# Performance work log

Hardware: AMD Instinct MI355X
Metric: run time of the kernel (lower is better)

The kernel has to match this reference:

```python
"""One inference step (prompt group + sample group) of a 2-layer hybrid recurrent decoder trunk.

Each layer (post-norm, DeepNorm residual scaling):
  z = x @ w_in (one combined input projection, columns split among all branches and gates)
  A: RG-LRU branch  (width-4 causal depthwise conv -> RG-LRU recurrence) * gelu(gate branch)
  B: short gated conv branch  B * conv_w3(C * h)
  C: S5 diagonal complex SSM (groups of 16 channels -> 64-dim complex state per group),
     Re(C state) + D u, then gelu + GLU
  each branch projected to D_MODEL, merged by per-channel sigmoid gates from z, then w_out
  x = LN(alpha*x + mixer(x));  x = LN(alpha*x + sqrelu_mlp(x))

Inputs:
  x_prompt (BATCH, SEQ, D_MODEL), x_sample (DEC_BATCH, DEC_SEQ, D_MODEL)
  state_lru_conv (DEPTH, DEC_BATCH, 3, LRU_WIDTH)   last 3 pre-conv rows of the RG-LRU branch
  state_lru_h    (DEPTH, DEC_BATCH, LRU_WIDTH)      RG-LRU hidden state
  state_sconv    (DEPTH, DEC_BATCH, 2, SC_WIDTH)    last 2 rows of C*h (short-conv input)
  state_ssm_re   (DEPTH, DEC_BATCH, SSM_GROUPS, SSM_STATE)  S5 state, real part
  state_ssm_im   (DEPTH, DEC_BATCH, SSM_GROUPS, SSM_STATE)  S5 state, imaginary part
  then the per-layer weights (leading DEPTH axis).
Outputs (tuple):
  y_prompt (BATCH, SEQ, D_MODEL), y_sample (DEC_BATCH, DEC_SEQ, D_MODEL),
  new_lru_conv_p (DEPTH, BATCH, 3, LRU_WIDTH), new_lru_h_p (DEPTH, BATCH, LRU_WIDTH),
  new_sconv_p (DEPTH, BATCH, 2, SC_WIDTH), new_ssm_re_p / new_ssm_im_p (DEPTH, BATCH, SSM_GROUPS, SSM_STATE),
  new_lru_conv_s (DEPTH, DEC_BATCH, 3, LRU_WIDTH), new_lru_h_s (DEPTH, DEC_BATCH, LRU_WIDTH),
  new_sconv_s (DEPTH, DEC_BATCH, 2, SC_WIDTH), new_ssm_re_s / new_ssm_im_s (DEPTH, DEC_BATCH, SSM_GROUPS, SSM_STATE)
"""
import math
import jax, jax.numpy as jnp
from jax import lax

D_MODEL = 1024
BATCH = 8
SEQ = 2048
DEPTH = 2
DEC_BATCH = 128
DEC_SEQ = 4

LRU_WIDTH = D_MODEL // 2
LRU_HEADS = 8
LRU_HEAD_DIM = LRU_WIDTH // LRU_HEADS
LRU_CONV = 4
LRU_C = 8.0
SC_WIDTH = D_MODEL // 2
SC_CONV = 3
SSM_WIDTH = D_MODEL // 2
SSM_GROUP = 16
SSM_GROUPS = SSM_WIDTH // SSM_GROUP
SSM_STATE = 64
N_BRANCH = 3
D_FF = 4 * D_MODEL
N_IN = 2 * LRU_WIDTH + 3 * SC_WIDTH + SSM_WIDTH + N_BRANCH * D_MODEL
SPLITS = [LRU_WIDTH, 2 * LRU_WIDTH, 2 * LRU_WIDTH + SC_WIDTH, 2 * LRU_WIDTH + 2 * SC_WIDTH,
          2 * LRU_WIDTH + 3 * SC_WIDTH, 2 * LRU_WIDTH + 3 * SC_WIDTH + SSM_WIDTH]
ALPHA = (2 * DEPTH) ** 0.25
BETA = (8 * DEPTH) ** -0.25
LN_EPS = 1e-5


F32 = jnp.float32


def layer_norm(x, g, b):
    xf = x.astype(F32)
    mu = jnp.mean(xf, axis=-1, keepdims=True)
    var = jnp.mean(jnp.square(xf - mu), axis=-1, keepdims=True)
    y = (xf - mu) * lax.rsqrt(var + LN_EPS) * g.astype(F32) + b.astype(F32)
    return y.astype(x.dtype)


def causal_conv(u, buf, w):
    K = w.shape[0]
    L = u.shape[1]
    up = jnp.concatenate([buf.astype(u.dtype), u], axis=1)
    out = up[:, 0:L] * w[0]
    for k in range(1, K):
        out = out + up[:, k:k + L] * w[k]
    return out, up[:, -(K - 1):]


def real_linear_scan(a, b, h0):
    def comb(e1, e2):
        a1, b1 = e1
        a2, b2 = e2
        return a1 * a2, a2 * b1 + b2
    A, B = lax.associative_scan(comb, (a, b), axis=1)
    h = A * h0[:, None] + B
    return h, h[:, -1]


def complex_linear_scan(a_re, a_im, b_re, b_im, h0_re, h0_im):
    def comb(e1, e2):
        ar1, ai1, br1, bi1 = e1
        ar2, ai2, br2, bi2 = e2
        return (ar2 * ar1 - ai2 * ai1, ar2 * ai1 + ai2 * ar1,
                ar2 * br1 - ai2 * bi1 + br2, ar2 * bi1 + ai2 * br1 + bi2)
    Ar, Ai, Br, Bi = lax.associative_scan(comb, (a_re, a_im, b_re, b_im), axis=1)
    h0r = h0_re[:, None]
    h0i = h0_im[:, None]
    h_re = Ar * h0r - Ai * h0i + Br
    h_im = Ar * h0i + Ai * h0r + Bi
    return h_re, h_im


def mixer(x, lru_conv_buf, lru_h, sc_buf, ssm_re, ssm_im, p):
    bsz, L, _ = x.shape
    dt_ = x.dtype
    z = x @ p["w_in"]
    xa, ya, sb, sc, sh, us, gl = jnp.split(z, SPLITS, axis=-1)

    xa_c, new_lru_conv = causal_conv(xa, lru_conv_buf, p["conv_a_w"])
    xa_c = xa_c + p["conv_a_b"]
    xh = xa_c.reshape(bsz, L, LRU_HEADS, LRU_HEAD_DIM)
    gx = jax.nn.sigmoid(jnp.einsum('blhi,hij->blhj', xh, p["gate_x_w"]).reshape(bsz, L, LRU_WIDTH) + p["gate_x_b"])
    ga = jax.nn.sigmoid(jnp.einsum('blhi,hij->blhj', xh, p["gate_a_w"]).reshape(bsz, L, LRU_WIDTH) + p["gate_a_b"])
    log_a = -LRU_C * ga.astype(F32) * jax.nn.softplus(-p["lru_lambda"].astype(F32))
    a = jnp.exp(log_a)
    bx = jnp.sqrt(-jnp.expm1(2.0 * log_a)) * (gx * xa_c).astype(F32)
    h, h_last = real_linear_scan(a, bx, lru_h.astype(F32))
    out_a = (h.astype(dt_) * jax.nn.gelu(ya)) @ p["proj_a"]

    u = sc * sh
    cu, new_sc = causal_conv(u, sc_buf, p["conv_b_w"])
    out_b = (sb * cu) @ p["proj_b"]

    a_re = p["ssm_a_re"].astype(F32)
    a_im = p["ssm_a_im"].astype(F32)
    step = jnp.exp(p["ssm_log_dt"].astype(F32))
    mag = jnp.exp(step * a_re)
    abar_re = mag * jnp.cos(step * a_im)
    abar_im = mag * jnp.sin(step * a_im)
    den = a_re * a_re + a_im * a_im
    nr = abar_re - 1.0
    ni = abar_im
    coef_re = (nr * a_re + ni * a_im) / den
    coef_im = (ni * a_re - nr * a_im) / den
    b_re = p["ssm_b_re"].astype(F32)
    b_im = p["ssm_b_im"].astype(F32)
    bbar_re = coef_re[..., None] * b_re - coef_im[..., None] * b_im
    bbar_im = coef_re[..., None] * b_im + coef_im[..., None] * b_re
    uf = us.astype(F32)
    ug = uf.reshape(bsz, L, SSM_GROUPS, SSM_GROUP)
    bu_re = jnp.einsum('blgc,gpc->blgp', ug, bbar_re)
    bu_im = jnp.einsum('blgc,gpc->blgp', ug, bbar_im)
    h_re, h_im = complex_linear_scan(jnp.broadcast_to(abar_re, bu_re.shape),
                                     jnp.broadcast_to(abar_im, bu_im.shape),
                                     bu_re, bu_im, ssm_re.astype(F32), ssm_im.astype(F32))
    y = (jnp.einsum('blgp,gcp->blgc', h_re, p["ssm_c_re"].astype(F32))
         - jnp.einsum('blgp,gcp->blgc', h_im, p["ssm_c_im"].astype(F32)))
    y = y.reshape(bsz, L, SSM_WIDTH) + p["ssm_d"].astype(F32) * uf
    zc = jax.nn.gelu(y).astype(dt_)
    out_c = (zc * jax.nn.sigmoid(zc @ p["glu_w"] + p["glu_b"])) @ p["proj_c"]

    g = jax.nn.sigmoid(gl).reshape(bsz, L, N_BRANCH, D_MODEL)
    m = g[:, :, 0] * out_a + g[:, :, 1] * out_b + g[:, :, 2] * out_c
    out = m @ p["w_out"]
    new_states = (new_lru_conv.astype(lru_conv_buf.dtype), h_last.astype(lru_h.dtype),
                  new_sc.astype(sc_buf.dtype), h_re[:, -1].astype(ssm_re.dtype),
                  h_im[:, -1].astype(ssm_im.dtype))
    return out, new_states


def trunk_layer(x, lru_conv_buf, lru_h, sc_buf, ssm_re, ssm_im, p):
    m, st = mixer(x, lru_conv_buf, lru_h, sc_buf, ssm_re, ssm_im, p)
    x = layer_norm(ALPHA * x + m, p["ln1_g"], p["ln1_b"])
    f = jnp.square(jax.nn.relu(x @ p["mlp_up"])) @ p["mlp_down"]
    x = layer_norm(ALPHA * x + f, p["ln2_g"], p["ln2_b"])
    return x, st


def setup_inputs(seed: int = 0) -> dict:
    key = jax.random.key(seed)
    ks = jax.random.split(key, 40)
    nrm = lambda k, s, sc: jax.random.normal(k, s, F32) * sc
    rad = jax.random.uniform(ks[12], (DEPTH, LRU_WIDTH), F32, 0.9, 0.999)
    n_idx = jnp.arange(SSM_STATE, dtype=F32)
    lo, hi = math.log(0.001), math.log(0.1)
    return {
        "x_prompt": nrm(ks[0], (BATCH, SEQ, D_MODEL), 1.0),
        "x_sample": nrm(ks[1], (DEC_BATCH, DEC_SEQ, D_MODEL), 1.0),
        "state_lru_conv": nrm(ks[2], (DEPTH, DEC_BATCH, LRU_CONV - 1, LRU_WIDTH), 1.0),
        "state_lru_h": nrm(ks[3], (DEPTH, DEC_BATCH, LRU_WIDTH), 0.5),
        "state_sconv": nrm(ks[4], (DEPTH, DEC_BATCH, SC_CONV - 1, SC_WIDTH), 0.5),
        "state_ssm_re": nrm(ks[5], (DEPTH, DEC_BATCH, SSM_GROUPS, SSM_STATE), 0.3),
        "state_ssm_im": nrm(ks[6], (DEPTH, DEC_BATCH, SSM_GROUPS, SSM_STATE), 0.3),
        "w_in": nrm(ks[7], (DEPTH, D_MODEL, N_IN), D_MODEL ** -0.5),
        "conv_a_w": nrm(ks[8], (DEPTH, LRU_CONV, LRU_WIDTH), LRU_CONV ** -0.5),
        "conv_a_b": nrm(ks[9], (DEPTH, LRU_WIDTH), 0.01),
        "gate_x_w": nrm(ks[10], (DEPTH, LRU_HEADS, LRU_HEAD_DIM, LRU_HEAD_DIM), LRU_HEAD_DIM ** -0.5),
        "gate_x_b": nrm(ks[11], (DEPTH, LRU_WIDTH), 0.01),
        "gate_a_w": nrm(ks[13], (DEPTH, LRU_HEADS, LRU_HEAD_DIM, LRU_HEAD_DIM), LRU_HEAD_DIM ** -0.5),
        "gate_a_b": nrm(ks[14], (DEPTH, LRU_WIDTH), 0.01),
        "lru_lambda": jnp.log(rad) - jnp.log1p(-rad),
        "conv_b_w": nrm(ks[15], (DEPTH, SC_CONV, SC_WIDTH), SC_CONV ** -0.5),
        "ssm_a_re": -0.5 + nrm(ks[16], (DEPTH, SSM_GROUPS, SSM_STATE), 0.01),
        "ssm_a_im": math.pi * n_idx + nrm(ks[17], (DEPTH, SSM_GROUPS, SSM_STATE), 0.01),
        "ssm_log_dt": lo + (hi - lo) * jax.random.uniform(ks[18], (DEPTH, SSM_GROUPS, SSM_STATE), F32),
        "ssm_b_re": nrm(ks[19], (DEPTH, SSM_GROUPS, SSM_STATE, SSM_GROUP), (2 * SSM_GROUP) ** -0.5),
        "ssm_b_im": nrm(ks[20], (DEPTH, SSM_GROUPS, SSM_STATE, SSM_GROUP), (2 * SSM_GROUP) ** -0.5),
        "ssm_c_re": nrm(ks[21], (DEPTH, SSM_GROUPS, SSM_GROUP, SSM_STATE), (2 * SSM_STATE) ** -0.5),
        "ssm_c_im": nrm(ks[22], (DEPTH, SSM_GROUPS, SSM_GROUP, SSM_STATE), (2 * SSM_STATE) ** -0.5),
        "ssm_d": nrm(ks[23], (DEPTH, SSM_WIDTH), 1.0),
        "glu_w": nrm(ks[24], (DEPTH, SSM_WIDTH, SSM_WIDTH), SSM_WIDTH ** -0.5),
        "glu_b": nrm(ks[25], (DEPTH, SSM_WIDTH), 0.01),
        "proj_a": nrm(ks[26], (DEPTH, LRU_WIDTH, D_MODEL), LRU_WIDTH ** -0.5),
        "proj_b": nrm(ks[27], (DEPTH, SC_WIDTH, D_MODEL), SC_WIDTH ** -0.5),
        "proj_c": nrm(ks[28], (DEPTH, SSM_WIDTH, D_MODEL), SSM_WIDTH ** -0.5),
        "w_out": nrm(ks[29], (DEPTH, D_MODEL, D_MODEL), BETA * D_MODEL ** -0.5),
        "ln1_g": 1.0 + nrm(ks[30], (DEPTH, D_MODEL), 0.01),
        "ln1_b": nrm(ks[31], (DEPTH, D_MODEL), 0.01),
        "mlp_up": nrm(ks[32], (DEPTH, D_MODEL, D_FF), D_MODEL ** -0.5),
        "mlp_down": nrm(ks[33], (DEPTH, D_FF, D_MODEL), BETA * D_FF ** -0.5),
        "ln2_g": 1.0 + nrm(ks[34], (DEPTH, D_MODEL), 0.01),
        "ln2_b": nrm(ks[35], (DEPTH, D_MODEL), 0.01),
    }


def reference(x_prompt, x_sample, state_lru_conv, state_lru_h, state_sconv, state_ssm_re, state_ssm_im,
              w_in, conv_a_w, conv_a_b, gate_x_w, gate_x_b, gate_a_w, gate_a_b, lru_lambda, conv_b_w,
              ssm_a_re, ssm_a_im, ssm_log_dt, ssm_b_re, ssm_b_im, ssm_c_re, ssm_c_im, ssm_d, glu_w, glu_b,
              proj_a, proj_b, proj_c, w_out, ln1_g, ln1_b, mlp_up, mlp_down, ln2_g, ln2_b):
    dt_ = x_prompt.dtype
    z_lru_conv = jnp.zeros((BATCH, LRU_CONV - 1, LRU_WIDTH), dt_)
    z_lru_h = jnp.zeros((BATCH, LRU_WIDTH), dt_)
    z_sconv = jnp.zeros((BATCH, SC_CONV - 1, SC_WIDTH), dt_)
    z_ssm = jnp.zeros((BATCH, SSM_GROUPS, SSM_STATE), dt_)

    yp, ys = x_prompt, x_sample
    sp = [[] for _ in range(5)]
    ss = [[] for _ in range(5)]
    for i in range(DEPTH):
        p = {
            "w_in": w_in[i], "conv_a_w": conv_a_w[i], "conv_a_b": conv_a_b[i],
            "gate_x_w": gate_x_w[i], "gate_x_b": gate_x_b[i], "gate_a_w": gate_a_w[i],
            "gate_a_b": gate_a_b[i], "lru_lambda": lru_lambda[i], "conv_b_w": conv_b_w[i],
            "ssm_a_re": ssm_a_re[i], "ssm_a_im": ssm_a_im[i], "ssm_log_dt": ssm_log_dt[i],
            "ssm_b_re": ssm_b_re[i], "ssm_b_im": ssm_b_im[i], "ssm_c_re": ssm_c_re[i],
            "ssm_c_im": ssm_c_im[i], "ssm_d": ssm_d[i], "glu_w": glu_w[i], "glu_b": glu_b[i],
            "proj_a": proj_a[i], "proj_b": proj_b[i], "proj_c": proj_c[i], "w_out": w_out[i],
            "ln1_g": ln1_g[i], "ln1_b": ln1_b[i], "mlp_up": mlp_up[i], "mlp_down": mlp_down[i],
            "ln2_g": ln2_g[i], "ln2_b": ln2_b[i],
        }
        yp, stp = trunk_layer(yp, z_lru_conv, z_lru_h, z_sconv, z_ssm, z_ssm, p)
        ys, sts = trunk_layer(ys, state_lru_conv[i], state_lru_h[i], state_sconv[i],
                              state_ssm_re[i], state_ssm_im[i], p)
        for j in range(5):
            sp[j].append(stp[j])
            ss[j].append(sts[j])
    new_lru_conv_p = jnp.stack(sp[0], 0)
    new_lru_h_p = jnp.stack(sp[1], 0)
    new_sconv_p = jnp.stack(sp[2], 0)
    new_ssm_re_p = jnp.stack(sp[3], 0)
    new_ssm_im_p = jnp.stack(sp[4], 0)
    new_lru_conv_s = jnp.stack(ss[0], 0)
    new_lru_h_s = jnp.stack(ss[1], 0)
    new_sconv_s = jnp.stack(ss[2], 0)
    new_ssm_re_s = jnp.stack(ss[3], 0)
    new_ssm_im_s = jnp.stack(ss[4], 0)
    return (yp, ys, new_lru_conv_p, new_lru_h_p, new_sconv_p, new_ssm_re_p, new_ssm_im_p,
            new_lru_conv_s, new_lru_h_s, new_sconv_s, new_ssm_re_s, new_ssm_im_s)
```

## Files before the change

### kernel.hip

```cpp
#include <hip/hip_runtime.h>
#include <hip/hip_cooperative_groups.h>
#include <cstdio>
namespace cg = cooperative_groups;
#define REP_GEMM 1
#define REP_G1 REP_GEMM
#define REP_GATE REP_GEMM
#define REP_Y REP_GEMM
#define REP_GLU REP_GEMM
#define REP_MERGE REP_GEMM
#define REP_UP REP_GEMM
#define REP_ELEM 1
#define REP_PREP REP_ELEM
#define REP_SG REP_ELEM
#define REP_CARRY REP_ELEM
#define REP_SAMPLE REP_ELEM
#define REP_LOCAL REP_ELEM
#define REP_LN2 REP_ELEM
#define DRY_CONV 0
#define DRY_APPLY 0
#define DRY_LN1 0
#define REP_SYNC 1
#define GSYNC() do { for (int _s = 0; _s < REP_SYNC; ++_s) { bar_n += (unsigned)G; gbar(bar_ctr, bar_n, wv_); } } while (0)

#define LAS __attribute__((address_space(3)))
typedef unsigned short bf16_t;
typedef short bf16x8 __attribute__((ext_vector_type(8)));
typedef float f32x4 __attribute__((ext_vector_type(4)));
typedef float f32x2 __attribute__((ext_vector_type(2)));
typedef unsigned u32x4 __attribute__((ext_vector_type(4)));
typedef unsigned u32x2 __attribute__((ext_vector_type(2)));

constexpr int MP = 16384, MS = 512, M = MP + MS, D = 1024, NIN = 6144, BW = 512, DFF = 4096;
constexpr int NTHR = 512;
constexpr float ALPHA = 1.41421356237f;
constexpr float LN_EPS = 1e-5f;

constexpr size_t S17 = (size_t)M * 512 * 2;
constexpr size_t OFF_WUP = 0;
constexpr size_t OFF_WDOWN = OFF_WUP + (size_t)4096 * 1024 * 2;
constexpr size_t OFF_R = OFF_WDOWN + (size_t)4096 * 1024 * 2;
constexpr size_t OFF_XB = OFF_R + 4 * S17;
constexpr size_t OFF_BIG = OFF_XB + 2 * S17;
constexpr size_t OFF_H = OFF_BIG;
constexpr size_t OFF_WIN = OFF_BIG;
constexpr size_t OFF_WP = OFF_WIN + (size_t)6144 * 1024 * 2;
constexpr size_t OFF_WGLU = OFF_WP + (size_t)3 * 1024 * 512 * 2;
constexpr size_t OFF_WOUT = OFF_WGLU + (size_t)512 * 512 * 2;
constexpr size_t OFF_WGATE = OFF_WOUT + (size_t)1024 * 1024 * 2;
constexpr size_t OFF_W1T = OFF_WGATE + (size_t)1024 * 512 * 2;
constexpr size_t OFF_WYT = OFF_W1T + (size_t)32 * 128 * 256 * 2;
constexpr size_t OFF_GL8 = OFF_WYT + (size_t)32 * 256 * 384 * 2;
constexpr size_t OFF_YA = OFF_GL8 + (size_t)M * 3072;
constexpr size_t OFF_APACK = OFF_YA + S17;
constexpr size_t OFF_S = OFF_APACK + (size_t)32 * 1024 * 384 * 2;
constexpr size_t OFF_MB = OFF_APACK;
constexpr size_t OFF_USS = OFF_S + (size_t)32 * 1024 * 128 * 4;
constexpr size_t OFF_CAR = OFF_USS + (size_t)512 * 512 * 2;
constexpr size_t OFF_BAR = OFF_CAR + (size_t)8 * 32 * 512 * 8;
constexpr size_t OFF_PD = OFF_BAR + 256;
constexpr size_t OFF_PW = OFF_GL8;
constexpr size_t PART_STRIDE = (size_t)MS * 1024;
constexpr size_t OFF_ZCS = OFF_PD + 3 * PART_STRIDE * 4;
constexpr size_t WS_END = OFF_ZCS + (size_t)MS * 512 * 2;
static_assert(OFF_PD >= OFF_H + (size_t)M * 4096 * 2, "down partials must not overlap h");
static_assert(WS_END <= (size_t)268435456, "workspace map exceeds 256 MiB");
static_assert(OFF_MB + (size_t)M * 1024 * 2 <= OFF_USS, "m overlay");
static_assert(OFF_H + (size_t)M * 4096 * 2 <= (size_t)268435456, "h overlay");

constexpr size_t O_Y = 0;
constexpr size_t O_LCP = (size_t)M * 1024;
constexpr size_t O_LHP = O_LCP + 2 * 8 * 3 * 512;
constexpr size_t O_SCP = O_LHP + 2 * 8 * 512;
constexpr size_t O_SRP = O_SCP + 2 * 8 * 2 * 512;
constexpr size_t O_SIP = O_SRP + 2 * 8 * 2048;
constexpr size_t O_LCS = O_SIP + 2 * 8 * 2048;
constexpr size_t O_LHS = O_LCS + 2 * 128 * 3 * 512;
constexpr size_t O_SCS = O_LHS + 2 * 128 * 512;
constexpr size_t O_SRS = O_SCS + 2 * 128 * 2 * 512;
constexpr size_t O_SIS = O_SRS + 2 * 128 * 2048;

struct Args { const float* in[36]; float* out; unsigned char* ws; };
typedef const __attribute__((address_space(4))) Args* AP;
__device__ __forceinline__ AP ld_args() {
#if defined(__HIP_DEVICE_COMPILE__)
    auto p = __builtin_amdgcn_kernarg_segment_ptr();
    asm volatile("" : "+s"(p));
    return (AP)p;
#else
    return nullptr;
#endif
}
enum { I_XP = 0, I_XS, I_SLC, I_SLH, I_SSC, I_SSR, I_SSI, I_WIN, I_CAW, I_CAB, I_GXW, I_GXB, I_GAW, I_GAB, I_LAM, I_CBW, I_SAR, I_SAI, I_SDT,
       I_SBR, I_SBI, I_SCR, I_SCI, I_SD, I_GLW, I_GLB, I_PA, I_PB, I_PC, I_WO, I_L1G, I_L1B, I_UP, I_DN, I_L2G, I_L2B };

__device__ __forceinline__ unsigned cvt_pk_bf16(float lo, float hi) { unsigned r; asm volatile("v_cvt_pk_bf16_f32 %0, %1, %2" : "=v"(r) : "v"(lo), "v"(hi)); return r; }
__device__ __forceinline__ bf16_t f2bf(float f) { return (bf16_t)(cvt_pk_bf16(f, 0.f) & 0xffffu); }
__device__ __forceinline__ float bf2f(unsigned short b) { return __uint_as_float(((unsigned)b) << 16); }
__device__ __forceinline__ float bflo(unsigned w) { return __uint_as_float(w << 16); }
__device__ __forceinline__ float bfhi(unsigned w) { return __uint_as_float(w & 0xffff0000u); }
__device__ __forceinline__ float sigm(float x) { return 1.0f / (1.0f + __expf(-x)); }
__device__ __forceinline__ float gelu_t(float x) { const float u = 0.7978845608f * (x + 0.044715f * x * x * x); return x / (1.0f + __expf(-2.0f * u)); }
__device__ __forceinline__ u32x4 pack8(const f32x4 a, const f32x4 b) { u32x4 w; w.x = cvt_pk_bf16(a[0], a[1]); w.y = cvt_pk_bf16(a[2], a[3]); w.z = cvt_pk_bf16(b[0], b[1]); w.w = cvt_pk_bf16(b[2], b[3]); return w; }
__device__ __forceinline__ void unpack8(const u32x4 w, float (&f)[8]) { f[0] = bflo(w.x); f[1] = bfhi(w.x); f[2] = bflo(w.y); f[3] = bfhi(w.y); f[4] = bflo(w.z); f[5] = bfhi(w.z); f[6] = bflo(w.w); f[7] = bfhi(w.w); }

__device__ __forceinline__ int otid(const int wv_) { int t = wv_ * 64 + (int)__builtin_amdgcn_mbcnt_hi(~0u, __builtin_amdgcn_mbcnt_lo(~0u, 0u)); asm volatile("" : "+v"(t)); return t; }

__device__ __forceinline__ void gbar(unsigned* ctr, unsigned target, const int wv_) {
    asm volatile("s_waitcnt vmcnt(0)" ::: "memory");
    __syncthreads();
    if (otid(wv_) == 0) {
        __builtin_amdgcn_fence(__ATOMIC_RELEASE, "agent");
        asm volatile("s_waitcnt vmcnt(0)" ::: "memory");
        __hip_atomic_fetch_add(ctr, 1u, __ATOMIC_RELAXED, __HIP_MEMORY_SCOPE_AGENT);
        while (__hip_atomic_load(ctr, __ATOMIC_RELAXED, __HIP_MEMORY_SCOPE_AGENT) < target) __builtin_amdgcn_s_sleep(1);
        __builtin_amdgcn_fence(__ATOMIC_ACQUIRE, "agent");
        asm volatile("s_waitcnt vmcnt(0)" ::: "memory");
    }
    __syncthreads();
}

constexpr int BM = 256, BK = 64, HALF = 128, HTB = HALF * BK * 2, STAGE_BYTES = 8 * HTB;
__device__ __forceinline__ int lds_byte(int r, int c) { const int st = (r >> 4) * 2 + (c >> 5), rr = r & 15, cc = c & 31, ob = rr * 64 + cc * 2; return st * 1024 + (ob ^ (((ob >> 9) & 1) << 5)); }
__device__ __forceinline__ void stage_rc(int b, int& R, int& C) { const int st = b / 1024, sb = b % 1024, swz = sb ^ (((sb >> 9) & 1) << 5); R = (st >> 1) * 16 + swz / 64; C = (st & 1) * 32 + (swz % 64) / 2; }
__device__ __forceinline__ int perm32(int rho) { const int n = rho >> 4, i = rho & 15; return 8 * (i >> 2) + 4 * n + (i & 3); }
struct Unit { int pm, pn, z; };
__device__ __forceinline__ void tile_map(int L, int nM, int nN, int& pm, int& pn) {
    const int nwg = nM * nN; int wgid = L;
    { const int q = nwg / 8, r = nwg % 8, xcd = wgid % 8, off = wgid / 8; wgid = (xcd < r ? xcd * (q + 1) : r * (q + 1) + (xcd - r) * q) + off; }
    const int nig = 8 * nN, gid = wgid / nig, fm = gid * 8, gsz = (nM - fm) < 8 ? (nM - fm) : 8;
    pm = fm + ((wgid % nig) % gsz); pn = (wgid % nig) / gsz;
}

template <class P>
__device__ __forceinline__ void gemm_phase(LAS unsigned char* lds, const P& p, const int wv_) {
    const int tid = otid(wv_), wid = __builtin_amdgcn_readfirstlane(tid >> 6), lane = tid & 63, wr = wid >> 2, wc = wid & 3, fr = lane & 15, fq = lane >> 4;
    unsigned voffA[2], voffB[2];
#pragma unroll
    for (int i = 0; i < 2; ++i) { int R, C; stage_rc(tid * 16 + i * 8192, R, C); const int Rb = P::PERM ? ((R & ~31) + perm32(R & 31)) : R;
        voffA[i] = (unsigned)(R * p.lda + C) * 2u; voffB[i] = (unsigned)(Rb * p.ldb + C) * 2u; }
    const size_t kstep = (size_t)(BK * 2);
    const size_t hA = (size_t)HALF * p.lda * 2, hB = (size_t)HALF * p.ldb * 2;
    const unsigned ldsw = (unsigned)wid * 1024u;
    const int aoff = lds_byte(wr * 64 + fr, fq * 8), boff = lds_byte(wc * 32 + fr, fq * 8);
#define PG8_SA(b, h) (((b) * 2 + (h)) * HTB)
#define PG8_SB(b, h) ((4 + (b) * 2 + (h)) * HTB)
#define PG8_STAGE(bufoff, gbase, voff) do { _Pragma("unroll") for (int _i = 0; _i < 2; ++_i) \
        __builtin_amdgcn_global_load_lds((const unsigned*)((const char*)(gbase) + (voff)[_i]), (LAS unsigned*)(lds + (bufoff) + ldsw + _i * 8192), 16, 0, 0); } while (0)
#define PG8_LDA(dst, b, h) do { _Pragma("unroll") for (int m = 0; m < 4; ++m) _Pragma("unroll") for (int k = 0; k < 2; ++k) dst[m][k] = *(const LAS bf16x8*)(lds + PG8_SA(b, h) + aoff + m * 2048 + k * 1024); } while (0)
#define PG8_LDB(dst, b, h) do { _Pragma("unroll") for (int n = 0; n < 2; ++n) _Pragma("unroll") for (int k = 0; k < 2; ++k) dst[n][k] = *(const LAS bf16x8*)(lds + PG8_SB(b, h) + boff + n * 2048 + k * 1024); } while (0)
#define PG8_MMA(ai, bj, At, Bt) do { __builtin_amdgcn_s_setprio(1); _Pragma("unroll") for (int m = 0; m < 4; ++m) _Pragma("unroll") for (int n = 0; n < 2; ++n) _Pragma("unroll") for (int k = 0; k < 2; ++k) \
        acc[ai][bj][m][n] = __builtin_amdgcn_mfma_f32_16x16x32_bf16(Bt[n][k], At[m][k], acc[ai][bj][m][n], 0, 0, 0); __builtin_amdgcn_s_setprio(0); } while (0)
#define PG8_WAIT_V(n) asm volatile("s_waitcnt vmcnt(" #n ")" ::: "memory")
#define PG8_WAIT_L(n) asm volatile("s_waitcnt lgkmcnt(" #n ")" ::: "memory")
#define PG8_BAR __builtin_amdgcn_s_barrier()
#define PG8_SCHED __builtin_amdgcn_sched_barrier(0)
    Unit cur, nxt; int ui = 0;
    if (!p.next(0, cur)) return;
    f32x4 acc[2][2][4][2];
#pragma unroll
    for (int a = 0; a < 2; ++a)
#pragma unroll
        for (int b = 0; b < 2; ++b)
#pragma unroll
            for (int m = 0; m < 4; ++m)
#pragma unroll
                for (int n = 0; n < 2; ++n) acc[a][b][m][n] = (f32x4){0.f, 0.f, 0.f, 0.f};
    bf16x8 At[4][2], B0[2][2], B1[2][2];
    const char* cA = p.aptr(cur); const char* cB = p.bptr(cur);
    PG8_STAGE(PG8_SB(0, 0), cB, voffB); PG8_STAGE(PG8_SA(0, 0), cA, voffA); PG8_STAGE(PG8_SB(0, 1), cB + hB, voffB); PG8_STAGE(PG8_SA(0, 1), cA + hA, voffA);
    if (wr == 1) PG8_BAR;
    PG8_WAIT_V(4); PG8_BAR;
    PG8_STAGE(PG8_SB(1, 0), cB + kstep, voffB); PG8_STAGE(PG8_SA(1, 0), cA + kstep, voffA); PG8_STAGE(PG8_SB(1, 1), cB + hB + kstep, voffB);
    PG8_WAIT_V(6); PG8_BAR;
    for (;;) {
        const bool has_next = p.next(ui + 1, nxt);
        const int nt = p.nt(cur);
        const char* nA = has_next ? p.aptr(nxt) : cA; const char* nB = has_next ? p.bptr(nxt) : cB;
        for (int t = 0; t < nt; t += 2) {
            const bool last = (t == nt - 2);
            const char* a1 = cA + (size_t)(t + 1) * kstep;
            const char* a2 = last ? nA : cA + (size_t)(t + 2) * kstep; const char* b2 = last ? nB : cB + (size_t)(t + 2) * kstep;
            const char* a3 = a2 + kstep; const char* b3 = b2 + kstep;
            PG8_LDB(B0, 0, 0); PG8_SCHED; PG8_LDA(At, 0, 0); PG8_STAGE(PG8_SA(1, 1), a1 + hA, voffA);
            PG8_WAIT_L(8); PG8_BAR; PG8_WAIT_L(0); PG8_MMA(0, 0, At, B0); PG8_BAR; PG8_SCHED;
            PG8_LDB(B1, 0, 1); PG8_STAGE(PG8_SB(0, 0), b2, voffB);
            PG8_BAR; PG8_WAIT_L(0); PG8_MMA(0, 1, At, B1); PG8_BAR;
            PG8_LDA(At, 0, 1); PG8_STAGE(PG8_SA(0, 0), a2, voffA);
            PG8_BAR; PG8_WAIT_L(0); PG8_MMA(1, 0, At, B0); PG8_BAR; PG8_SCHED;
            PG8_STAGE(PG8_SB(0, 1), b2 + hB, voffB);
            PG8_WAIT_V(6); PG8_BAR; PG8_MMA(1, 1, At, B1); PG8_BAR;
            PG8_LDB(B0, 1, 0); PG8_SCHED; PG8_LDA(At, 1, 0); PG8_STAGE(PG8_SA(0, 1), a2 + hA, voffA);
            PG8_WAIT_L(8); PG8_BAR; PG8_WAIT_L(0); PG8_MMA(0, 0, At, B0); PG8_BAR; PG8_SCHED;
            PG8_LDB(B1, 1, 1); PG8_STAGE(PG8_SB(1, 0), b3, voffB);
            PG8_BAR; PG8_WAIT_L(0); PG8_MMA(0, 1, At, B1); PG8_BAR;
            PG8_LDA(At, 1, 1); PG8_STAGE(PG8_SA(1, 0), a3, voffA);
            PG8_BAR; PG8_WAIT_L(0); PG8_MMA(1, 0, At, B0); PG8_BAR; PG8_SCHED;
            PG8_STAGE(PG8_SB(1, 1), b3 + hB, voffB);
            PG8_WAIT_V(6); PG8_BAR; PG8_MMA(1, 1, At, B1); PG8_BAR;
        }
        Unit eu = cur;
        asm volatile("" : "+s"(eu.pm), "+s"(eu.pn), "+s"(eu.z));
        const bool rst = p.epi(acc, eu, wr, wc, fr, fq);
        if (!has_next) break;
        if (rst) {
#pragma unroll
            for (int a = 0; a < 2; ++a)
#pragma unroll
                for (int b = 0; b < 2; ++b)
#pragma unroll
                    for (int m = 0; m < 4; ++m)
#pragma unroll
                        for (int n = 0; n < 2; ++n) acc[a][b][m][n] = (f32x4){0.f, 0.f, 0.f, 0.f};
        }
        cur = nxt; cA = nA; cB = nB; ++ui;
    }
    PG8_WAIT_V(0);
    if (wr == 0) PG8_BAR;
    PG8_BAR;
#undef PG8_SA
#undef PG8_SB
#undef PG8_STAGE
#undef PG8_LDA
#undef PG8_LDB
#undef PG8_MMA
#undef PG8_WAIT_V
#undef PG8_WAIT_L
#undef PG8_BAR
#undef PG8_SCHED
}
typedef f32x4 Acc[2][2][4][2];

struct PG1 {
    __device__ __forceinline__ int nt(const Unit&) const { return K / BK; }
    static constexpr bool PERM = true;
    int K, lda, ldb, G, c;
    const bf16_t* A; const bf16_t* Bt;
    bf16_t *xa, *ya, *sb, *sc, *sh, *apack, *uss; unsigned char* gl8;
    __device__ __forceinline__ bool next(int i, Unit& u) const { const long L = (long)i * G + c; if (L >= 66 * 24) return false; tile_map((int)L, 66, 24, u.pm, u.pn); u.z = 0; return true; }
    __device__ __forceinline__ const char* aptr(const Unit& u) const { return (const char*)A + (size_t)u.pm * 256 * 1024 * 2; }
    __device__ __forceinline__ const char* bptr(const Unit& u) const { return (const char*)Bt + (size_t)u.pn * 256 * 1024 * 2; }
    __device__ __forceinline__ bool epi(Acc& acc, const Unit& u, int wr, int wc, int fr, int fq) const {
        const int pn = u.pn;
        if (pn < 10) {
            const int b = pn >> 1; bf16_t* base = b == 0 ? xa : b == 1 ? ya : b == 2 ? sb : b == 3 ? sc : sh;
#pragma unroll
            for (int ai = 0; ai < 2; ++ai)
#pragma unroll
                for (int m = 0; m < 4; ++m) { const size_t r = (size_t)u.pm * 256 + ai * 128 + wr * 64 + m * 16 + fr;
#pragma unroll
                    for (int bj = 0; bj < 2; ++bj) { const int col = (pn & 1) * 256 + bj * 128 + wc * 32 + 8 * fq;
                        *(u32x4*)(base + r * 512 + col) = pack8(acc[ai][bj][m][0], acc[ai][bj][m][1]); } }
        } else if (pn < 12) {
#pragma unroll
            for (int ai = 0; ai < 2; ++ai)
#pragma unroll
                for (int m = 0; m < 4; ++m) { const int r = u.pm * 256 + ai * 128 + wr * 64 + m * 16 + fr;
#pragma unroll
                    for (int bj = 0; bj < 2; ++bj) { const int cc = (pn - 10) * 256 + bj * 128 + wc * 32 + 8 * fq;
                        bf16_t* dst = (u.pm < 64) ? apack + ((size_t)((cc >> 4) * 1024 + (r >> 4)) * 384 + 128 + (r & 15) * 16 + (cc & 15)) : uss + (size_t)(r - MP) * 512 + cc;
                        *(u32x4*)dst = pack8(acc[ai][bj][m][0], acc[ai][bj][m][1]); } }
        } else {
#pragma unroll
            for (int ai = 0; ai < 2; ++ai)
#pragma unroll
                for (int m = 0; m < 4; ++m) { const size_t r = (size_t)u.pm * 256 + ai * 128 + wr * 64 + m * 16 + fr;
#pragma unroll
                    for (int bj = 0; bj < 2; ++bj) { const int col = (pn - 12) * 256 + bj * 128 + wc * 32 + 8 * fq;
                        unsigned q[8];
#pragma unroll
                        for (int n = 0; n < 2; ++n)
#pragma unroll
                            for (int j = 0; j < 4; ++j) { int v = (int)(sigm(acc[ai][bj][m][n][j]) * 256.0f); v = v < 0 ? 0 : (v > 255 ? 255 : v); q[n * 4 + j] = (unsigned)v; }
                        u32x2 w; w.x = q[0] | (q[1] << 8) | (q[2] << 16) | (q[3] << 24); w.y = q[4] | (q[5] << 8) | (q[6] << 16) | (q[7] << 24);
                        *(u32x2*)(gl8 + r * 3072 + col) = w; } }
        }
        return true;
    }
};

struct PGate {
    __device__ __forceinline__ int nt(const Unit&) const { return K / BK; }
    static constexpr bool PERM = false;
    int K, lda, ldb, G, c;
    const bf16_t* A; const bf16_t* Bt;
    const float *gxb, *gab, *lam; float* aout; bf16_t* bxout;
    __device__ __forceinline__ bool next(int i, Unit& u) const { const long L = (long)i * G + c; if (L >= 66 * 4) return false; tile_map((int)L, 66, 4, u.pm, u.pn); u.z = 0; return true; }
    __device__ __forceinline__ const char* aptr(const Unit& u) const { return (const char*)A + (size_t)u.pm * 256 * 512 * 2; }
    __device__ __forceinline__ const char* bptr(const Unit& u) const { return (const char*)Bt + (size_t)u.pn * 256 * 512 * 2; }
    __device__ __forceinline__ bool epi(Acc& acc, const Unit& u, int wr, int wc, int fr, int fq) const {
#pragma unroll
        for (int n = 0; n < 2; ++n) {
            const int ch0 = u.pn * 128 + wc * 32 + n * 16 + 4 * fq;
            const f32x4 bx4 = *(const f32x4*)(gxb + ch0), ba4 = *(const f32x4*)(gab + ch0), lm4 = *(const f32x4*)(lam + ch0);
            f32x4 kk;
#pragma unroll
            for (int j = 0; j < 4; ++j) kk[j] = -8.0f * log1pf(expf(-lm4[j]));
#pragma unroll
            for (int ai = 0; ai < 2; ++ai)
#pragma unroll
                for (int m = 0; m < 4; ++m) { const size_t r = (size_t)u.pm * 256 + ai * 128 + wr * 64 + m * 16 + fr;
                    const u32x2 xw = *(const u32x2*)(A + r * 512 + ch0);
                    const float xc[4] = {bflo(xw.x), bfhi(xw.x), bflo(xw.y), bfhi(xw.y)};
                    f32x4 av; float bv[4];
#pragma unroll
                    for (int j = 0; j < 4; ++j) { const float gx = sigm(acc[ai][0][m][n][j] + bx4[j]), ga = sigm(acc[ai][1][m][n][j] + ba4[j]);
                        const float la = kk[j] * ga; av[j] = __expf(la); bv[j] = __builtin_amdgcn_sqrtf(fmaxf(1.0f - av[j] * av[j], 0.f)) * gx * xc[j]; }
                    *(f32x4*)(aout + r * 512 + ch0) = av;
                    u32x2 w; w.x = cvt_pk_bf16(bv[0], bv[1]); w.y = cvt_pk_bf16(bv[2], bv[3]);
                    *(u32x2*)(bxout + r * 512 + ch0) = w; }
        }
        return true;
    }
};

struct PY {
    __device__ __forceinline__ int nt(const Unit&) const { return K / BK; }
    static constexpr bool PERM = true;
    int K, lda, ldb, G, c;
    const bf16_t* apack; const bf16_t* wyt; const float* dvec; bf16_t* zc;
    __device__ __forceinline__ bool next(int i, Unit& u) const { const long L = (long)i * G + c; if (L >= 128) return false; u.pm = (int)L; u.pn = (int)L >> 2; u.z = 0; return true; }
    __device__ __forceinline__ const char* aptr(const Unit& u) const { return (const char*)apack + (size_t)u.pm * 256 * 384 * 2; }
    __device__ __forceinline__ const char* bptr(const Unit& u) const { return (const char*)wyt + (size_t)u.pn * 256 * 384 * 2; }
    __device__ __forceinline__ bool epi(Acc& acc, const Unit& u, int wr, int wc, int fr, int fq) const {
        const int g = u.pn;
#pragma unroll
        for (int bj = 0; bj < 2; ++bj) {
            const int n0 = bj * 128 + wc * 32 + 8 * fq, ti = n0 >> 4, c0 = n0 & 15;
            const f32x4 d0 = *(const f32x4*)(dvec + g * 16 + c0), d1 = *(const f32x4*)(dvec + g * 16 + c0 + 4);
#pragma unroll
            for (int ai = 0; ai < 2; ++ai)
#pragma unroll
                for (int m = 0; m < 4; ++m) { const int rr = (u.pm & 3) * 256 + ai * 128 + wr * 64 + m * 16 + fr;
                    const u32x4 uw = *(const u32x4*)(apack + ((size_t)(g * 1024 + rr) * 384 + 128 + n0));
                    float uf[8]; unpack8(uw, uf);
                    f32x4 y0, y1;
#pragma unroll
                    for (int j = 0; j < 4; ++j) { y0[j] = gelu_t(acc[ai][bj][m][0][j] + d0[j] * uf[j]); y1[j] = gelu_t(acc[ai][bj][m][1][j] + d1[j] * uf[4 + j]); }
                    const size_t tok = (size_t)(rr >> 7) * 2048 + (rr & 127) * 16 + ti;
                    *(u32x4*)(zc + tok * 512 + g * 16 + c0) = pack8(y0, y1); }
        }
        return true;
    }
};

struct PGlu {
    __device__ __forceinline__ int nt(const Unit&) const { return K / BK; }
    static constexpr bool PERM = true;
    int K, lda, ldb, G, c, sample;
    const bf16_t* A; const bf16_t* As; const bf16_t* Bt; const float* bias; bf16_t* out;
    __device__ __forceinline__ bool next(int i, Unit& u) const {
        if (sample) { const int j = c - 128; if (i != 0 || j < 0 || j >= 4) return false; u.pm = 64 + (j >> 1); u.pn = j & 1; u.z = 0; return true; }
        const long L = (long)i * G + c; if (L >= 64 * 2) return false; tile_map((int)L, 64, 2, u.pm, u.pn); u.z = 0; return true; }
    __device__ __forceinline__ const bf16_t* arow0(const Unit& u) const { return u.pm < 64 ? A + (size_t)u.pm * 256 * 512 : As + (size_t)(u.pm - 64) * 256 * 512; }
    __device__ __forceinline__ const char* aptr(const Unit& u) const { return (const char*)arow0(u); }
    __device__ __forceinline__ const char* bptr(const Unit& u) const { return (const char*)Bt + (size_t)u.pn * 256 * 512 * 2; }
    __device__ __forceinline__ bool epi(Acc& acc, const Unit& u, int wr, int wc, int fr, int fq) const {
        const bf16_t* zsrc = arow0(u);
#pragma unroll
        for (int bj = 0; bj < 2; ++bj) {
            const int col = u.pn * 256 + bj * 128 + wc * 32 + 8 * fq;
            const f32x4 b0 = *(const f32x4*)(bias + col), b1 = *(const f32x4*)(bias + col + 4);
#pragma unroll
            for (int ai = 0; ai < 2; ++ai)
#pragma unroll
                for (int m = 0; m < 4; ++m) { const int rl = ai * 128 + wr * 64 + m * 16 + fr; const size_t r = (size_t)u.pm * 256 + rl;
                    const u32x4 zw = *(const u32x4*)(zsrc + (size_t)rl * 512 + col); float zf[8]; unpack8(zw, zf);
                    f32x4 y0, y1;
#pragma unroll
                    for (int j = 0; j < 4; ++j) { y0[j] = zf[j] * sigm(acc[ai][bj][m][0][j] + b0[j]); y1[j] = zf[4 + j] * sigm(acc[ai][bj][m][1][j] + b1[j]); }
                    *(u32x4*)(out + r * 512 + col) = pack8(y0, y1); }
        }
        return true;
    }
};

struct PMerge {
    __device__ __forceinline__ int nt(const Unit&) const { return K / BK; }
    static constexpr bool PERM = true;
    int K, lda, ldb, G, c, sample;
    const bf16_t* a0; const bf16_t* wp; const unsigned char* gl8; bf16_t* mb;
    __device__ __forceinline__ bool next(int i, Unit& u) const { const int ti = i / 3;
        if (sample) { const int j = c - (G - 8); if (ti != 0 || j < 0) return false; u.pm = 64 + (j >> 2); u.pn = j & 3; u.z = i; return true; }
        const long L = (long)ti * G + c; if (L >= 64 * 4) return false; tile_map((int)L, 64, 4, u.pm, u.pn); u.z = i - ti * 3; return true; }
    __device__ __forceinline__ const char* aptr(const Unit& u) const { const size_t off = (u.z == 2) ? (OFF_XB + S17 - OFF_R) : (size_t)u.z * S17; return (const char*)a0 + off + (size_t)u.pm * 256 * 512 * 2; }
    __device__ __forceinline__ const char* bptr(const Unit& u) const { return (const char*)wp + ((size_t)u.z * 1024 + (size_t)u.pn * 256) * 512 * 2; }
    __device__ __forceinline__ bool epi(Acc& acc, const Unit& u, int wr, int wc, int fr, int fq) const {
        const int br = u.z;
#pragma unroll
        for (int ai = 0; ai < 2; ++ai)
#pragma unroll
            for (int m = 0; m < 4; ++m) { const size_t r = (size_t)u.pm * 256 + ai * 128 + wr * 64 + m * 16 + fr;
#pragma unroll
                for (int bj = 0; bj < 2; ++bj) { const int col = u.pn * 256 + bj * 128 + wc * 32 + 8 * fq;
                    const u32x2 qc = *(const u32x2*)(gl8 + r * 3072 + br * 1024 + col);
                    if (br < 2) {
                        const u32x2 qn = *(const u32x2*)(gl8 + r * 3072 + (br + 1) * 1024 + col);
#pragma unroll
                        for (int j = 0; j < 4; ++j) {
                            const float gc0 = (float)((qc.x >> (8 * j)) & 255u) + 0.5f, gn0 = (float)((qn.x >> (8 * j)) & 255u) + 0.5f;
                            const float gc1 = (float)((qc.y >> (8 * j)) & 255u) + 0.5f, gn1 = (float)((qn.y >> (8 * j)) & 255u) + 0.5f;
                            acc[ai][bj][m][0][j] *= gc0 / gn0; acc[ai][bj][m][1][j] *= gc1 / gn1; }
                    } else {
                        f32x4 y0, y1;
#pragma unroll
                        for (int j = 0; j < 4; ++j) {
                            y0[j] = acc[ai][bj][m][0][j] * (((float)((qc.x >> (8 * j)) & 255u) + 0.5f) * (1.0f / 256.0f));
                            y1[j] = acc[ai][bj][m][1][j] * (((float)((qc.y >> (8 * j)) & 255u) + 0.5f) * (1.0f / 256.0f)); }
                        *(u32x4*)(mb + r * 1024 + col) = pack8(y0, y1);
                    } } }
        return br == 2;
    }
};

struct PWout {
    static constexpr bool PERM = false;
    int K, lda, ldb, G, c;
    const bf16_t* A; const bf16_t* Bt; const float* xp; const float* xs; float* R; float* part;
    __device__ __forceinline__ int nt(const Unit& u) const { return u.z < 0 ? 16 : 4; }
    __device__ __forceinline__ bool next(int i, Unit& u) const {
        const int nP = c < 256 ? (256 - c + G - 1) / G : 0;
        if (i < nP) { tile_map(i * G + c, 64, 4, u.pm, u.pn); u.z = -1; return true; }
        const int j = (i - nP) * G + c; if (j >= 32) return false;
        u.pm = 64 + (j >> 4); u.pn = (j >> 2) & 3; u.z = j & 3; return true; }
    __device__ __forceinline__ const char* aptr(const Unit& u) const { return (const char*)A + (size_t)u.pm * 256 * 1024 * 2 + (u.z < 0 ? 0 : u.z * 512); }
    __device__ __forceinline__ const char* bptr(const Unit& u) const { return (const char*)Bt + (size_t)u.pn * 256 * 1024 * 2 + (u.z < 0 ? 0 : u.z * 512); }
    __device__ __forceinline__ bool epi(Acc& acc, const Unit& u, int wr, int wc, int fr, int fq) const {
        const float* xsrc = (u.pm < 64) ? xp + (size_t)u.pm * 256 * 1024 : xs + (size_t)(u.pm - 64) * 256 * 1024;
#pragma unroll
        for (int ai = 0; ai < 2; ++ai)
#pragma unroll
            for (int m = 0; m < 4; ++m) { const int rl = ai * 128 + wr * 64 + m * 16 + fr; const size_t r = (size_t)u.pm * 256 + rl;
#pragma unroll
                for (int bj = 0; bj < 2; ++bj)
#pragma unroll
                    for (int n = 0; n < 2; ++n) { const int col = u.pn * 256 + bj * 128 + wc * 32 + n * 16 + 4 * fq;
                        float* pp = R + r * 1024 + col;
                        if (u.z <= 0) { const f32x4 xv = *(const f32x4*)(xsrc + (size_t)rl * 1024 + col); *(f32x4*)pp = xv * ALPHA + acc[ai][bj][m][n]; }
                        else *(f32x4*)(part + (size_t)(u.z - 1) * PART_STRIDE + (r - MP) * 1024 + col) = acc[ai][bj][m][n]; } }
        return true;
    }
};

struct PUp {
    __device__ __forceinline__ int nt(const Unit&) const { return K / BK; }
    static constexpr bool PERM = true;
    int K, lda, ldb, G, c;
    const bf16_t* A; const bf16_t* Bt; bf16_t* h;
    __device__ __forceinline__ bool next(int i, Unit& u) const { const long L = (long)i * G + c; if (L >= 66 * 16) return false; tile_map((int)L, 66, 16, u.pm, u.pn); u.z = 0; return true; }
    __device__ __forceinline__ const char* aptr(const Unit& u) const { return (const char*)A + (size_t)u.pm * 256 * 1024 * 2; }
    __device__ __forceinline__ const char* bptr(const Unit& u) const { return (const char*)Bt + (size_t)u.pn * 256 * 1024 * 2; }
    __device__ __forceinline__ bool epi(Acc& acc, const Unit& u, int wr, int wc, int fr, int fq) const {
#pragma unroll
        for (int ai = 0; ai < 2; ++ai)
#pragma unroll
            for (int m = 0; m < 4; ++m) { const size_t r = (size_t)u.pm * 256 + ai * 128 + wr * 64 + m * 16 + fr;
#pragma unroll
                for (int bj = 0; bj < 2; ++bj) { const int col = u.pn * 256 + bj * 128 + wc * 32 + 8 * fq;
                    f32x4 y0, y1;
#pragma unroll
                    for (int j = 0; j < 4; ++j) { const float v0 = fmaxf(acc[ai][bj][m][0][j], 0.f), v1 = fmaxf(acc[ai][bj][m][1][j], 0.f); y0[j] = v0 * v0; y1[j] = v1 * v1; }
                    *(u32x4*)(h + r * 4096 + col) = pack8(y0, y1); } }
        return true;
    }
};

struct PDown {
    static constexpr bool PERM = false;
    int K, lda, ldb, G, c;
    const bf16_t* A; const bf16_t* Bt; float* R; float* part;
    __device__ __forceinline__ int nt(const Unit& u) const { return u.z < 0 ? 64 : 16; }
    __device__ __forceinline__ bool next(int i, Unit& u) const {
        const int nP = c < 256 ? (256 - c + G - 1) / G : 0;
        if (i < nP) { tile_map(i * G + c, 64, 4, u.pm, u.pn); u.z = -1; return true; }
        const int j = (i - nP) * G + c; if (j >= 32) return false;
        u.pm = 64 + (j >> 4); u.pn = (j >> 2) & 3; u.z = j & 3; return true; }
    __device__ __forceinline__ const char* aptr(const Unit& u) const { return (const char*)A + (size_t)u.pm * 256 * 4096 * 2 + (u.z < 0 ? 0 : u.z * 2048); }
    __device__ __forceinline__ const char* bptr(const Unit& u) const { return (const char*)Bt + (size_t)u.pn * 256 * 4096 * 2 + (u.z < 0 ? 0 : u.z * 2048); }
    __device__ __forceinline__ bool epi(Acc& acc, const Unit& u, int wr, int wc, int fr, int fq) const {
#pragma unroll
        for (int ai = 0; ai < 2; ++ai)
#pragma unroll
            for (int m = 0; m < 4; ++m) { const size_t r = (size_t)u.pm * 256 + ai * 128 + wr * 64 + m * 16 + fr;
#pragma unroll
                for (int bj = 0; bj < 2; ++bj)
#pragma unroll
                    for (int n = 0; n < 2; ++n) { const int col = u.pn * 256 + bj * 128 + wc * 32 + n * 16 + 4 * fq;
                        float* pp = R + r * 1024 + col;
                        if (u.z <= 0) { const f32x4 xv = *(const f32x4*)pp; *(f32x4*)pp = xv + acc[ai][bj][m][n]; }
                        else *(f32x4*)(part + (size_t)(u.z - 1) * PART_STRIDE + (r - MP) * 1024 + col) = acc[ai][bj][m][n]; } }
        return true;
    }
};

__device__ __forceinline__ void tconv_tile4(const float* W, bf16_t* Wt, int K, int N, int tk, int tn4, float* sm, const int wv_) {
    const int tid = otid(wv_), r = tid >> 3, c8 = (tid & 7) * 8;
    const float* src = W + (size_t)(tk * 64 + r) * N + tn4 * 256 + c8;
    f32x4 v[4][2];
#pragma unroll
    for (int q = 0; q < 4; ++q) { v[q][0] = *(const f32x4*)(src + q * 64); v[q][1] = *(const f32x4*)(src + q * 64 + 4); }
#pragma unroll
    for (int q = 0; q < 4; ++q)
#pragma unroll
        for (int j = 0; j < 4; ++j) { sm[q * 4160 + r * 65 + c8 + j] = v[q][0][j]; sm[q * 4160 + r * 65 + c8 + 4 + j] = v[q][1][j]; }
    __syncthreads();
    const int n = tid >> 3, k8 = (tid & 7) * 8;
#pragma unroll
    for (int q = 0; q < 4; ++q) { const float* t = sm + q * 4160;
        u32x4 w;
        w.x = cvt_pk_bf16(t[(k8 + 0) * 65 + n], t[(k8 + 1) * 65 + n]); w.y = cvt_pk_bf16(t[(k8 + 2) * 65 + n], t[(k8 + 3) * 65 + n]);
        w.z = cvt_pk_bf16(t[(k8 + 4) * 65 + n], t[(k8 + 5) * 65 + n]); w.w = cvt_pk_bf16(t[(k8 + 6) * 65 + n], t[(k8 + 7) * 65 + n]);
        *(u32x4*)(Wt + (size_t)(tn4 * 256 + q * 64 + n) * K + tk * 64 + k8) = w; }
    __syncthreads();
}

__device__ __forceinline__ void abar_pow(const float* are, const float* aim, const float* ldt, int sp, float e, float& pr, float& pi) {
    const float step = expf(ldt[sp]); const float x = e * step * are[sp], th = e * step * aim[sp];
    float s, c; sincosf(th, &s, &c); const float mg = expf(x); pr = mg * c; pi = mg * s;
}
__device__ __forceinline__ void ssm_coef(const float* are, const float* aim, const float* ldt, int sp, float& cr, float& ci) {
    const float step = expf(ldt[sp]); const float ar = are[sp], ai = aim[sp];
    const float x = step * ar, th = step * ai;
    float s, c; sincosf(th, &s, &c); const float em1 = expm1f(x); const float sh = sinf(0.5f * th);
    const float nr = em1 * c - 2.0f * sh * sh, ni = (em1 + 1.0f) * s;
    const float den = ar * ar + ai * ai;
    cr = (nr * ar + ni * ai) / den; ci = (ni * ar - nr * ai) / den;
}

__device__ __forceinline__ void prep_layer(AP a, int layer, float* sm, const int wv_) {
    unsigned char* ws = a->ws;
    const int G = gridDim.x;
    for (int t = blockIdx.x; t < 1072; t += G) {
        const float* W; bf16_t* Wt; int K, N, tt;
        if (t < 384) { tt = t; W = a->in[I_WIN] + (size_t)layer * 1024 * 6144; Wt = (bf16_t*)(ws + OFF_WIN); K = 1024; N = 6144; }
        else if (t < 480) { const int j = (t - 384) / 32; tt = (t - 384) % 32; W = a->in[I_PA + j] + (size_t)layer * 512 * 1024; Wt = (bf16_t*)(ws + OFF_WP) + (size_t)j * 1024 * 512; K = 512; N = 1024; }
        else if (t < 496) { tt = t - 480; W = a->in[I_GLW] + (size_t)layer * 512 * 512; Wt = (bf16_t*)(ws + OFF_WGLU); K = 512; N = 512; }
        else if (t < 560) { tt = t - 496; W = a->in[I_WO] + (size_t)layer * 1024 * 1024; Wt = (bf16_t*)(ws + OFF_WOUT); K = 1024; N = 1024; }
        else if (t < 816) { tt = t - 560; W = a->in[I_UP] + (size_t)layer * 1024 * 4096; Wt = (bf16_t*)(ws + OFF_WUP); K = 1024; N = 4096; }
        else { tt = t - 816; W = a->in[I_DN] + (size_t)layer * 4096 * 1024; Wt = (bf16_t*)(ws + OFF_WDOWN); K = 4096; N = 1024; }
        const int ntn = N / 256; tconv_tile4(W, Wt, K, N, tt / ntn, tt % ntn, sm, wv_);
    }
    const int gt = blockIdx.x * NTHR + otid(wv_), GT = G * NTHR;
    {
        bf16_t* wg = (bf16_t*)(ws + OFF_WGATE);
        for (int idx = gt; idx < 1024 * 64; idx += GT) {
            const int n = idx >> 6, k0 = (idx & 63) * 8; const int pn = n >> 8, bj = (n >> 7) & 1, ch = pn * 128 + (n & 127), hd = ch >> 6, j = ch & 63;
            u32x4 w = (u32x4){0u, 0u, 0u, 0u};
            if ((k0 >> 6) == hd) { const float* src = a->in[bj ? I_GAW : I_GXW] + (size_t)layer * 8 * 64 * 64 + (size_t)hd * 4096 + (size_t)(k0 & 63) * 64 + j;
                w.x = cvt_pk_bf16(src[0], src[64]); w.y = cvt_pk_bf16(src[128], src[192]); w.z = cvt_pk_bf16(src[256], src[320]); w.w = cvt_pk_bf16(src[384], src[448]); }
            *(u32x4*)(wg + (size_t)n * 512 + k0) = w;
        }
    }
    const float* are = a->in[I_SAR] + layer * 2048; const float* aim = a->in[I_SAI] + layer * 2048; const float* ldt = a->in[I_SDT] + layer * 2048;
    const float* bre = a->in[I_SBR] + layer * 32768; const float* bim = a->in[I_SBI] + layer * 32768;
    const float* cre = a->in[I_SCR] + layer * 32768; const float* cim = a->in[I_SCI] + layer * 32768;
    {
        bf16_t* w1 = (bf16_t*)(ws + OFF_W1T);
        for (int idx = gt; idx < 32 * 128 * 32; idx += GT) {
            const int g = idx >> 12, n = (idx >> 5) & 127, k0 = (idx & 31) * 8, j = k0 >> 4, c0 = k0 & 15, p = n & 63, part = n >> 6, sp = g * 64 + p;
            float pr, pi, cr, ci; abar_pow(are, aim, ldt, sp, (float)(15 - j), pr, pi); ssm_coef(are, aim, ldt, sp, cr, ci);
            const float qr = pr * cr - pi * ci, qi = pr * ci + pi * cr;
            float o[8];
#pragma unroll
            for (int q = 0; q < 8; ++q) { const float br = bre[sp * 16 + c0 + q], bi = bim[sp * 16 + c0 + q]; o[q] = part ? (qr * bi + qi * br) : (qr * br - qi * bi); }
            u32x4 w; w.x = cvt_pk_bf16(o[0], o[1]); w.y = cvt_pk_bf16(o[2], o[3]); w.z = cvt_pk_bf16(o[4], o[5]); w.w = cvt_pk_bf16(o[6], o[7]);
            *(u32x4*)(w1 + ((size_t)(g * 128 + n) * 256 + k0)) = w;
        }
    }
    {
        bf16_t* wy = (bf16_t*)(ws + OFF_WYT);
        for (int idx = gt; idx < 32 * 256 * 16; idx += GT) {
            const int g = idx >> 12, n = (idx >> 4) & 255, k0 = (idx & 15) * 8, i = n >> 4, c = n & 15, part = k0 >> 6, p0 = k0 & 63;
            float o[8];
#pragma unroll
            for (int q = 0; q < 8; ++q) { const int p = p0 + q, sp = g * 64 + p; float pr, pi; abar_pow(are, aim, ldt, sp, (float)(i + 1), pr, pi);
                const float xr = cre[(g * 16 + c) * 64 + p], xi = cim[(g * 16 + c) * 64 + p];
                o[q] = part ? -(xr * pi + xi * pr) : (xr * pr - xi * pi); }
            u32x4 w; w.x = cvt_pk_bf16(o[0], o[1]); w.y = cvt_pk_bf16(o[2], o[3]); w.z = cvt_pk_bf16(o[4], o[5]); w.w = cvt_pk_bf16(o[6], o[7]);
            *(u32x4*)(wy + ((size_t)(g * 256 + n) * 384 + k0)) = w;
        }
        for (int idx = gt; idx < 32 * 256 * 4; idx += GT) {
            const int pq = idx & 3, c2 = (idx >> 2) & 15, c = (idx >> 6) & 15, g = idx >> 10;
            float km[16];
#pragma unroll
            for (int d = 0; d < 16; ++d) km[d] = 0.f;
            for (int pp = 0; pp < 16; ++pp) { const int p = pq * 16 + pp, sp = g * 64 + p; float ar, ai, cr, ci; abar_pow(are, aim, ldt, sp, 1.0f, ar, ai); ssm_coef(are, aim, ldt, sp, cr, ci);
                const float br = bre[sp * 16 + c2], bi = bim[sp * 16 + c2];
                const float bbr = cr * br - ci * bi, bbi = cr * bi + ci * br;
                const float xr = cre[(g * 16 + c) * 64 + p], xi = cim[(g * 16 + c) * 64 + p];
                float tr = xr * bbr - xi * bbi, ti = xr * bbi + xi * bbr;
#pragma unroll
                for (int d = 0; d < 16; ++d) { km[d] += tr; const float nr = tr * ar - ti * ai, ni = tr * ai + ti * ar; tr = nr; ti = ni; } }
#pragma unroll
            for (int d = 0; d < 16; ++d) { km[d] += __shfl_xor(km[d], 1); km[d] += __shfl_xor(km[d], 2); }
#pragma unroll
            for (int d = 0; d < 16; ++d) if ((d & 3) == pq) { const bf16_t kb = f2bf(km[d]);
                for (int i = d; i < 16; ++i) wy[(size_t)(g * 256 + i * 16 + c) * 384 + 128 + (i - d) * 16 + c2] = kb;
                if (d > 0) for (int i = 0; i < 16 - d; ++i) wy[(size_t)(g * 256 + i * 16 + c) * 384 + 128 + (i + d) * 16 + c2] = (bf16_t)0; }
        }
    }
}

__device__ __forceinline__ void prep_x(AP a, const int wv_) {
    bf16_t* xb = (bf16_t*)(a->ws + OFF_XB);
    const int gt = blockIdx.x * NTHR + otid(wv_), GT = gridDim.x * NTHR;
    for (int idx = gt; idx < M * 128; idx += GT) {
        const size_t e = (size_t)idx * 8; const float* src = e < (size_t)MP * 1024 ? a->in[I_XP] + e : a->in[I_XS] + (e - (size_t)MP * 1024);
        const f32x4 v0 = *(const f32x4*)src, v1 = *(const f32x4*)(src + 4);
        *(u32x4*)(xb + e) = pack8(v0, v1);
    }
}

__device__ __forceinline__ void conv_phase(AP a, int layer, bf16_t* bin_out, const int wv_) {
    unsigned char* ws = a->ws;
    const bf16_t* xa = (const bf16_t*)(ws + OFF_R); bf16_t* sb = (bf16_t*)(ws + OFF_R + S17);
    const bf16_t* sc = (const bf16_t*)(ws + OFF_R + 2 * S17); const bf16_t* sh = (const bf16_t*)(ws + OFF_R + 3 * S17);
    bf16_t* xac = (bf16_t*)(ws + OFF_XB);
    const float* caw = a->in[I_CAW] + layer * 4 * 512; const float* cab = a->in[I_CAB] + layer * 512; const float* cbw = a->in[I_CBW] + layer * 3 * 512;
    const int gt = blockIdx.x * NTHR + otid(wv_), GT = gridDim.x * NTHR;
    for (int idx = gt; idx < (2048 + 128) * 64; idx += GT) {
        const int seg = idx >> 6, c0 = (idx & 63) * 8;
        const bool prompt = seg < 2048;
        int row0, nrows;
        float x0[8], x1[8], x2[8], u1[8], u2[8];
        if (prompt) { row0 = seg * 8; nrows = 8; const bool first = (seg & 255) == 0;
            if (first) {
#pragma unroll
                for (int j = 0; j < 8; ++j) { x0[j] = 0.f; x1[j] = 0.f; x2[j] = 0.f; u1[j] = 0.f; u2[j] = 0.f; }
            } else {
                unpack8(*(const u32x4*)(xa + (size_t)(row0 - 3) * 512 + c0), x0); unpack8(*(const u32x4*)(xa + (size_t)(row0 - 2) * 512 + c0), x1); unpack8(*(const u32x4*)(xa + (size_t)(row0 - 1) * 512 + c0), x2);
                float s1[8], s2[8];
                unpack8(*(const u32x4*)(sc + (size_t)(row0 - 2) * 512 + c0), u1); unpack8(*(const u32x4*)(sh + (size_t)(row0 - 2) * 512 + c0), s1);
                unpack8(*(const u32x4*)(sc + (size_t)(row0 - 1) * 512 + c0), u2); unpack8(*(const u32x4*)(sh + (size_t)(row0 - 1) * 512 + c0), s2);
#pragma unroll
                for (int j = 0; j < 8; ++j) { u1[j] *= s1[j]; u2[j] *= s2[j]; }
            }
        } else { const int b = seg - 2048; row0 = MP + b * 4; nrows = 4;
            const float* lc = a->in[I_SLC] + ((size_t)(layer * 128 + b) * 3) * 512 + c0; const float* scs = a->in[I_SSC] + ((size_t)(layer * 128 + b) * 2) * 512 + c0;
#pragma unroll
            for (int j = 0; j < 8; ++j) { x0[j] = lc[j]; x1[j] = lc[512 + j]; x2[j] = lc[1024 + j]; u1[j] = scs[j]; u2[j] = scs[512 + j]; }
        }
        float w0[8], w1[8], w2[8], w3[8], wb[8], v0[8], v1[8], v2[8];
#pragma unroll
        for (int j = 0; j < 8; ++j) { w0[j] = caw[c0 + j]; w1[j] = caw[512 + c0 + j]; w2[j] = caw[1024 + c0 + j]; w3[j] = caw[1536 + c0 + j]; wb[j] = cab[c0 + j];
            v0[j] = cbw[c0 + j]; v1[j] = cbw[512 + c0 + j]; v2[j] = cbw[1024 + c0 + j]; }
        for (int t0 = 0; t0 < nrows; t0 += 2) {
            u32x4 lx[2], lc[2], lh[2], lb[2];
#pragma unroll
            for (int k = 0; k < 2; ++k) { const size_t off = (size_t)(row0 + t0 + k) * 512 + c0;
                lx[k] = *(const u32x4*)(xa + off); lc[k] = *(const u32x4*)(sc + off); lh[k] = *(const u32x4*)(sh + off); lb[k] = *(const u32x4*)(sb + off); }
#pragma unroll
            for (int k = 0; k < 2; ++k) { const size_t off = (size_t)(row0 + t0 + k) * 512 + c0;
                float xv[8], scv[8], shv[8], sbv[8];
                unpack8(lx[k], xv); unpack8(lc[k], scv); unpack8(lh[k], shv); unpack8(lb[k], sbv);
                f32x4 o0, o1, q0, q1;
#pragma unroll
                for (int j = 0; j < 8; ++j) {
                    const float o = w0[j] * x0[j] + w1[j] * x1[j] + w2[j] * x2[j] + w3[j] * xv[j] + wb[j];
                    const float uu = scv[j] * shv[j]; const float cu = v0[j] * u1[j] + v1[j] * u2[j] + v2[j] * uu; const float bi = sbv[j] * cu;
                    if (j < 4) { o0[j] = o; q0[j] = bi; } else { o1[j - 4] = o; q1[j - 4] = bi; }
                    x0[j] = x1[j]; x1[j] = x2[j]; x2[j] = xv[j]; u1[j] = u2[j]; u2[j] = uu;
                }
                *(u32x4*)(xac + off) = pack8(o0, o1);
                *(u32x4*)(bin_out + off) = pack8(q0, q1); }
        }
        if (prompt) { if ((seg & 255) == 255) { const int b = seg >> 8;
                float* o1 = a->out + O_LCP + ((size_t)(layer * 8 + b) * 3) * 512 + c0; float* o2 = a->out + O_SCP + ((size_t)(layer * 8 + b) * 2) * 512 + c0;
#pragma unroll
                for (int j = 0; j < 8; ++j) { o1[j] = x0[j]; o1[512 + j] = x1[j]; o1[1024 + j] = x2[j]; o2[j] = u1[j]; o2[512 + j] = u2[j]; } }
        } else { const int b = seg - 2048;
            float* o1 = a->out + O_LCS + ((size_t)(layer * 128 + b) * 3) * 512 + c0; float* o2 = a->out + O_SCS + ((size_t)(layer * 128 + b) * 2) * 512 + c0;
#pragma unroll
            for (int j = 0; j < 8; ++j) { o1[j] = x0[j]; o1[512 + j] = x1[j]; o1[1024 + j] = x2[j]; o2[j] = u1[j]; o2[512 + j] = u2[j]; }
        }
    }
}

__device__ __forceinline__ void ssm_s_gemm(AP a, const int wv_) {
    const bf16_t* apack = (const bf16_t*)(a->ws + OFF_APACK); const bf16_t* w1 = (const bf16_t*)(a->ws + OFF_W1T); float* S = (float*)(a->ws + OFF_S);
    const int tid_ = otid(wv_); const int lane = tid_ & 63, wv = blockIdx.x * 8 + (tid_ >> 6), NW = gridDim.x * 8;
    const int lr = lane & 15, kq = lane >> 4;
    for (int t = wv; t < 1024; t += NW) {
        const int g = t >> 5, rt = (t >> 1) & 15, ct = t & 1;
        f32x4 acc[4][4];
#pragma unroll
        for (int i = 0; i < 4; ++i)
#pragma unroll
            for (int j = 0; j < 4; ++j) acc[i][j] = (f32x4){0.f, 0.f, 0.f, 0.f};
        const bf16_t* ab = apack + ((size_t)(g * 1024 + rt * 64 + lr) * 384 + 128 + kq * 8);
        const bf16_t* bb = w1 + ((size_t)(g * 128 + ct * 64 + lr) * 256 + kq * 8);
#pragma unroll 2
        for (int ks = 0; ks < 8; ++ks) {
            bf16x8 af[4], bf[4];
#pragma unroll
            for (int i = 0; i < 4; ++i) { af[i] = *(const bf16x8*)(ab + (size_t)i * 16 * 384 + ks * 32); bf[i] = *(const bf16x8*)(bb + (size_t)i * 16 * 256 + ks * 32); }
#pragma unroll
            for (int i = 0; i < 4; ++i)
#pragma unroll
                for (int j = 0; j < 4; ++j) acc[i][j] = __builtin_amdgcn_mfma_f32_16x16x32_bf16(af[i], bf[j], acc[i][j], 0, 0, 0);
        }
#pragma unroll
        for (int i = 0; i < 4; ++i)
#pragma unroll
            for (int j = 0; j < 4; ++j)
#pragma unroll
                for (int q = 0; q < 4; ++q) S[(size_t)(g * 1024 + rt * 64 + i * 16 + kq * 4 + q) * 128 + ct * 64 + j * 16 + lr] = acc[i][j][q];
    }
}

__device__ __forceinline__ void ssm_carry(AP a, int layer, float* sm, const int wv_) {
    bf16_t* apack = (bf16_t*)(a->ws + OFF_APACK); const float* S = (const float*)(a->ws + OFF_S);
    const int tid = otid(wv_), p = tid & 63, seg = tid >> 6;
    for (int pair = blockIdx.x; pair < 256; pair += gridDim.x) {
        const int b = pair >> 5, g = pair & 31, sp = g * 64 + p;
        float ar, ai, Ar, Ai;
        abar_pow(a->in[I_SAR] + layer * 2048, a->in[I_SAI] + layer * 2048, a->in[I_SDT] + layer * 2048, sp, 16.0f, ar, ai);
        abar_pow(a->in[I_SAR] + layer * 2048, a->in[I_SAI] + layer * 2048, a->in[I_SDT] + layer * 2048, sp, 256.0f, Ar, Ai);
        const size_t rbase = (size_t)g * 1024 + b * 128 + seg * 16;
        float sr[16], si[16];
#pragma unroll
        for (int j = 0; j < 16; ++j) { sr[j] = S[(rbase + j) * 128 + p]; si[j] = S[(rbase + j) * 128 + 64 + p]; }
        float hr = 0.f, hi = 0.f;
#pragma unroll
        for (int j = 0; j < 16; ++j) { const float nr = ar * hr - ai * hi + sr[j], ni = ar * hi + ai * hr + si[j]; sr[j] = hr; si[j] = hi; hr = nr; hi = ni; }
        sm[seg * 128 + p] = hr; sm[seg * 128 + 64 + p] = hi;
        __syncthreads();
        float cr = 0.f, ci = 0.f;
        for (int s2 = 0; s2 < seg; ++s2) { const float er = sm[s2 * 128 + p], ei = sm[s2 * 128 + 64 + p]; const float nr = Ar * cr - Ai * ci + er, ni = Ar * ci + Ai * cr + ei; cr = nr; ci = ni; }
        if (seg == 7) { const float fr_ = Ar * cr - Ai * ci + hr, fi_ = Ar * ci + Ai * cr + hi;
            a->out[O_SRP + (size_t)(layer * 8 + b) * 2048 + sp] = fr_; a->out[O_SIP + (size_t)(layer * 8 + b) * 2048 + sp] = fi_; }
#pragma unroll
        for (int j = 0; j < 16; ++j) { apack[(rbase + j) * 384 + p] = f2bf(sr[j] + cr); apack[(rbase + j) * 384 + 64 + p] = f2bf(si[j] + ci);
            const float nr = ar * cr - ai * ci, ni = ar * ci + ai * cr; cr = nr; ci = ni; }
        __syncthreads();
    }
}

__device__ __forceinline__ void ssm_sample(AP a, int layer, int wv, int NW, const int wv_) {
    const bf16_t* uss = (const bf16_t*)(a->ws + OFF_USS); bf16_t* zc = (bf16_t*)(a->ws + OFF_ZCS);
    const float* are = a->in[I_SAR] + layer * 2048; const float* aim = a->in[I_SAI] + layer * 2048; const float* ldt = a->in[I_SDT] + layer * 2048;
    const float* bre = a->in[I_SBR] + layer * 32768; const float* bim = a->in[I_SBI] + layer * 32768;
    const float* cre = a->in[I_SCR] + layer * 32768; const float* cim = a->in[I_SCI] + layer * 32768; const float* dv = a->in[I_SD] + layer * 512;
    const int lane = otid(wv_) & 63;
    for (int t = wv; t < 128 * 32; t += NW) {
        const int b = t >> 5, g = t & 31, sp = g * 64 + lane;
        float ar, ai, cr, ci; abar_pow(are, aim, ldt, sp, 1.0f, ar, ai); ssm_coef(are, aim, ldt, sp, cr, ci);
        float bbr[16], bbi[16], xr[16], xi[16];
#pragma unroll
        for (int c = 0; c < 16; ++c) { const float br = bre[sp * 16 + c], bi = bim[sp * 16 + c]; bbr[c] = cr * br - ci * bi; bbi[c] = cr * bi + ci * br;
            xr[c] = cre[(g * 16 + c) * 64 + lane]; xi[c] = cim[(g * 16 + c) * 64 + lane]; }
        float hr = a->in[I_SSR][(size_t)(layer * 128 + b) * 2048 + sp], hi = a->in[I_SSI][(size_t)(layer * 128 + b) * 2048 + sp];
        const float dme = lane < 16 ? dv[g * 16 + lane] : 0.f;
        for (int tt = 0; tt < 4; ++tt) {
            const bf16_t* up = uss + (size_t)(b * 4 + tt) * 512 + g * 16;
            const u32x4 w0 = *(const u32x4*)up, w1 = *(const u32x4*)(up + 8);
            float u[16]; { float t0[8], t1[8]; unpack8(w0, t0); unpack8(w1, t1);
#pragma unroll
                for (int c = 0; c < 8; ++c) { u[c] = t0[c]; u[8 + c] = t1[c]; } }
            float br_ = 0.f, bi_ = 0.f;
#pragma unroll
            for (int c = 0; c < 16; ++c) { br_ += bbr[c] * u[c]; bi_ += bbi[c] * u[c]; }
            const float nr = ar * hr - ai * hi + br_, ni = ar * hi + ai * hr + bi_; hr = nr; hi = ni;
            float mine = 0.f, ume = 0.f;
#pragma unroll
            for (int c = 0; c < 16; ++c) { float y = xr[c] * hr - xi[c] * hi;
#pragma unroll
                for (int o = 32; o >= 1; o >>= 1) y += __shfl_xor(y, o);
                if (lane == c) { mine = y; ume = u[c]; } }
            if (lane < 16) zc[(size_t)(b * 4 + tt) * 512 + g * 16 + lane] = f2bf(gelu_t(mine + dme * ume));
        }
        a->out[O_SRS + (size_t)(layer * 128 + b) * 2048 + sp] = hr; a->out[O_SIS + (size_t)(layer * 128 + b) * 2048 + sp] = hi;
    }
}

__device__ __forceinline__ void lru_local(AP a, const int wv_) {
    const float* av = (const float*)(a->ws + OFF_R + 2 * S17); const bf16_t* bx = (const bf16_t*)(a->ws + OFF_R); f32x2* car = (f32x2*)(a->ws + OFF_CAR);
    const int gt = blockIdx.x * NTHR + otid(wv_), GT = gridDim.x * NTHR;
    for (int idx = gt; idx < 8 * 32 * 512; idx += GT) {
        const int c = idx & 511, sc = idx >> 9;
        const size_t base = (size_t)sc * 64 * 512 + c;
        float P = 1.f, h = 0.f;
        for (int t0 = 0; t0 < 64; t0 += 16) {
            float aa[16]; bf16_t bb[16];
#pragma unroll
            for (int j = 0; j < 16; ++j) { aa[j] = av[base + (size_t)(t0 + j) * 512]; bb[j] = bx[base + (size_t)(t0 + j) * 512]; }
#pragma unroll
            for (int j = 0; j < 16; ++j) { h = aa[j] * h + bf2f(bb[j]); P *= aa[j]; }
        }
        car[idx] = (f32x2){P, h};
    }
}
template <int B>
__device__ __forceinline__ float lru_run(const float* av, const bf16_t* bx, bf16_t* ao, const bf16_t* ya, size_t base, int n, float h) {
    for (int t0 = 0; t0 < n; t0 += B) {
        float aa[B]; bf16_t bb[B], yy[B];
#pragma unroll
        for (int j = 0; j < B; ++j) { const size_t o = base + (size_t)(t0 + j) * 512; aa[j] = av[o]; bb[j] = bx[o]; yy[j] = ya[o]; }
        bf16_t oo[B];
#pragma unroll
        for (int j = 0; j < B; ++j) { h = aa[j] * h + bf2f(bb[j]); oo[j] = f2bf(h * gelu_t(bf2f(yy[j]))); }
#pragma unroll
        for (int j = 0; j < B; ++j) ao[base + (size_t)(t0 + j) * 512] = oo[j];
    }
    return h;
}
__device__ __forceinline__ void lru_apply(AP a, int layer, bf16_t* ao, int mode, const int wv_) {
    const float* av = (const float*)(a->ws + OFF_R + 2 * S17); const bf16_t* bx = (const bf16_t*)(a->ws + OFF_R); const f32x2* car = (const f32x2*)(a->ws + OFF_CAR);
    const bf16_t* ya = (const bf16_t*)(a->ws + OFF_YA);
    const int G = gridDim.x, bid = blockIdx.x;
    if (mode == 0) {
        if (bid >= G - 8) return;
        const int GP = G - 8; int v = bid - 128; if (v < 0) v += GP;
        for (int idx = v * NTHR + otid(wv_); idx < 8 * 32 * 512; idx += GP * NTHR) {
            const int c = idx & 511, sc = idx >> 9, seq = sc >> 5, chunk = sc & 31;
            float h = 0.f;
            f32x2 ph[31];
#pragma unroll
            for (int k = 0; k < 31; ++k) ph[k] = car[(seq * 32 + (k < chunk ? k : 0)) * 512 + c];
#pragma unroll
            for (int k = 0; k < 31; ++k) if (k < chunk) h = ph[k].x * h + ph[k].y;
            h = lru_run<8>(av, bx, ao, ya, (size_t)sc * 64 * 512 + c, 64, h);
            if (chunk == 31) a->out[O_LHP + (size_t)(layer * 8 + seq) * 512 + c] = h;
        }
    } else {
        for (int j = bid * NTHR + otid(wv_); j < 128 * 512; j += G * NTHR) {
            const int c = j & 511, b = j >> 9;
            float h = a->in[I_SLH][(size_t)(layer * 128 + b) * 512 + c];
            h = lru_run<4>(av, bx, ao, ya, (size_t)(MP + b * 4) * 512 + c, 4, h);
            a->out[O_LHS + (size_t)(layer * 128 + b) * 512 + c] = h;
        }
    }
}

__device__ __forceinline__ void ln_phase(const float* src, float* dst32, bf16_t* dst16, const float* gam, const float* bet, const float scale32, const float* part, const int wv_) {
    const int tid_ = otid(wv_); const int lane = tid_ & 63, wv = blockIdx.x * 8 + (tid_ >> 6), NW = gridDim.x * 8;
    for (int r0 = wv; r0 < M; r0 += 3 * NW) {
        f32x4 v[3][4];
#pragma unroll
        for (int k = 0; k < 3; ++k) { const int r = r0 + k * NW; const float* row = src + (size_t)(r < M ? r : r0) * 1024;
#pragma unroll
            for (int i = 0; i < 4; ++i) v[k][i] = *(const f32x4*)(row + i * 256 + lane * 4);
            if (r >= MP && r < M) {
#pragma unroll
                for (int q = 0; q < 3; ++q)
#pragma unroll
                    for (int i = 0; i < 4; ++i) v[k][i] += *(const f32x4*)(part + (size_t)q * PART_STRIDE + (size_t)(r - MP) * 1024 + i * 256 + lane * 4); } }
#pragma unroll
        for (int k = 0; k < 3; ++k) { const int r = r0 + k * NW;
            float s = 0.f;
#pragma unroll
            for (int i = 0; i < 4; ++i) s += (v[k][i][0] + v[k][i][1]) + (v[k][i][2] + v[k][i][3]);
#pragma unroll
            for (int o = 32; o >= 1; o >>= 1) s += __shfl_xor(s, o);
            const float mu = s * (1.0f / 1024.0f); float q = 0.f;
#pragma unroll
            for (int i = 0; i < 4; ++i) { const f32x4 d = v[k][i] - mu; q += (d[0] * d[0] + d[1] * d[1]) + (d[2] * d[2] + d[3] * d[3]); }
#pragma unroll
            for (int o = 32; o >= 1; o >>= 1) q += __shfl_xor(q, o);
            const float rs = rsqrtf(q * (1.0f / 1024.0f) + LN_EPS);
            if (r < M) {
#pragma unroll
                for (int i = 0; i < 4; ++i) { const int col = i * 256 + lane * 4; const f32x4 gg = *(const f32x4*)(gam + col), bb = *(const f32x4*)(bet + col);
                    const f32x4 y = (v[k][i] - mu) * rs * gg + bb;
                    *(f32x4*)(dst32 + (size_t)r * 1024 + col) = y * scale32;
                    u32x2 w; w.x = cvt_pk_bf16(y[0], y[1]); w.y = cvt_pk_bf16(y[2], y[3]);
                    *(u32x2*)(dst16 + (size_t)r * 1024 + col) = w; }
            }
        }
    }
}

__global__ void __launch_bounds__(NTHR, 2) fwd_megakernel(Args a_unused) {
    extern __shared__ __attribute__((aligned(16))) unsigned char lds_raw[];
    cg::grid_group grid = cg::this_grid();
    LAS unsigned char* lds = (LAS unsigned char*)lds_raw;
    const int G = gridDim.x, bid = blockIdx.x;
    const int wv_ = __builtin_amdgcn_readfirstlane((int)threadIdx.x >> 6);

    for (int rep = 0; rep < REP_PREP; ++rep) { const AP a = ld_args(); prep_layer(a, 0, (float*)lds_raw, wv_); prep_x(a, wv_); }
    grid.sync();
    unsigned bar_n = 0; unsigned* bar_ctr; { const AP a = ld_args(); bar_ctr = (unsigned*)(a->ws + OFF_BAR); }

#pragma unroll 1
    for (int layer = 0; layer < 2; ++layer) {
        { const AP a = ld_args(); unsigned char* ws = a->ws;
          PG1 p; p.K = 1024; p.lda = 1024; p.ldb = 1024; p.G = G; p.c = bid; p.A = (const bf16_t*)(ws + OFF_XB); p.Bt = (const bf16_t*)(ws + OFF_WIN);
          p.xa = (bf16_t*)(ws + OFF_R); p.ya = (bf16_t*)(ws + OFF_YA); p.sb = (bf16_t*)(ws + OFF_R + S17); p.sc = (bf16_t*)(ws + OFF_R + 2 * S17); p.sh = (bf16_t*)(ws + OFF_R + 3 * S17);
          p.apack = (bf16_t*)(ws + OFF_APACK); p.uss = (bf16_t*)(ws + OFF_USS); p.gl8 = ws + OFF_GL8;
          for (int rep = 0; rep < REP_G1; ++rep) gemm_phase(lds, p, wv_); }
        GSYNC();
        if (DRY_CONV) { const AP a = ld_args(); conv_phase(a, layer, (bf16_t*)(a->ws + OFF_XB + S17), wv_); }
        { const AP a = ld_args(); conv_phase(a, layer, (bf16_t*)(a->ws + OFF_R + S17), wv_); }
        for (int rep = 0; rep < REP_SG; ++rep) { const AP a = ld_args(); ssm_s_gemm(a, wv_); }
        GSYNC();
        for (int rep = 0; rep < REP_CARRY; ++rep) { const AP a = ld_args(); ssm_carry(a, layer, (float*)lds_raw, wv_); }
        { const AP a = ld_args(); unsigned char* ws = a->ws;
          PGate p; p.K = 512; p.lda = 512; p.ldb = 512; p.G = G; p.c = bid; p.A = (const bf16_t*)(ws + OFF_XB); p.Bt = (const bf16_t*)(ws + OFF_WGATE);
          p.gxb = a->in[I_GXB] + layer * 512; p.gab = a->in[I_GAB] + layer * 512; p.lam = a->in[I_LAM] + layer * 512;
          p.aout = (float*)(ws + OFF_R + 2 * S17); p.bxout = (bf16_t*)(ws + OFF_R);
          for (int rep = 0; rep < REP_GATE; ++rep) gemm_phase(lds, p, wv_); }
        for (int rep = 0; rep < REP_SAMPLE; ++rep) if (bid >= 8) { const AP a = ld_args(); ssm_sample(a, layer, (bid - 8) * 8 + wv_, (G - 8) * 8, wv_); }
        GSYNC();
        { const AP a = ld_args(); unsigned char* ws = a->ws;
          PY p; p.K = 384; p.lda = 384; p.ldb = 384; p.G = G; p.c = bid; p.apack = (const bf16_t*)(ws + OFF_APACK); p.wyt = (const bf16_t*)(ws + OFF_WYT);
          p.dvec = a->in[I_SD] + layer * 512; p.zc = (bf16_t*)(ws + OFF_XB);
          for (int rep = 0; rep < REP_Y; ++rep) gemm_phase(lds, p, wv_); }
        { const AP a = ld_args(); unsigned char* ws = a->ws;
          PGlu p; p.K = 512; p.lda = 512; p.ldb = 512; p.G = G; p.c = bid; p.sample = 1; p.A = (const bf16_t*)(ws + OFF_XB); p.As = (const bf16_t*)(ws + OFF_ZCS); p.Bt = (const bf16_t*)(ws + OFF_WGLU);
          p.bias = a->in[I_GLB] + layer * 512; p.out = (bf16_t*)(ws + OFF_XB + S17);
          gemm_phase(lds, p, wv_); }
        { const AP a = ld_args(); lru_apply(a, layer, (bf16_t*)(a->ws + OFF_R), 1, wv_); }
        for (int rep = 0; rep < REP_LOCAL; ++rep) { const AP a = ld_args(); lru_local(a, wv_); }
        GSYNC();
        { const AP a = ld_args(); unsigned char* ws = a->ws;
          PGlu p; p.K = 512; p.lda = 512; p.ldb = 512; p.G = G; p.c = bid; p.sample = 0; p.A = (const bf16_t*)(ws + OFF_XB); p.As = (const bf16_t*)(ws + OFF_ZCS); p.Bt = (const bf16_t*)(ws + OFF_WGLU);
          p.bias = a->in[I_GLB] + layer * 512; p.out = (bf16_t*)(ws + OFF_XB + S17);
          for (int rep = 0; rep < REP_GLU; ++rep) gemm_phase(lds, p, wv_); }
        { const AP a = ld_args(); unsigned char* ws = a->ws;
          PMerge p; p.K = 512; p.lda = 512; p.ldb = 512; p.G = G; p.c = bid; p.sample = 1; p.a0 = (const bf16_t*)(ws + OFF_R);
          p.wp = (const bf16_t*)(ws + OFF_WP); p.gl8 = ws + OFF_GL8; p.mb = (bf16_t*)(ws + OFF_MB);
          gemm_phase(lds, p, wv_); }
        if (DRY_APPLY) { const AP a = ld_args(); lru_apply(a, layer, (bf16_t*)(a->ws + OFF_S), 0, wv_); }
        { const AP a = ld_args(); lru_apply(a, layer, (bf16_t*)(a->ws + OFF_R), 0, wv_); }
        GSYNC();
        { const AP a = ld_args(); unsigned char* ws = a->ws;
          PMerge p; p.K = 512; p.lda = 512; p.ldb = 512; p.G = G; p.c = bid; p.sample = 0; p.a0 = (const bf16_t*)(ws + OFF_R);
          p.wp = (const bf16_t*)(ws + OFF_WP); p.gl8 = ws + OFF_GL8; p.mb = (bf16_t*)(ws + OFF_MB);
          for (int rep = 0; rep < REP_MERGE; ++rep) gemm_phase(lds, p, wv_); }
        GSYNC();
        { const AP a = ld_args(); unsigned char* ws = a->ws;
          PWout p; p.K = 1024; p.lda = 1024; p.ldb = 1024; p.G = G; p.c = bid; p.A = (const bf16_t*)(ws + OFF_MB); p.Bt = (const bf16_t*)(ws + OFF_WOUT);
          p.xp = layer == 0 ? a->in[I_XP] : a->out; p.xs = layer == 0 ? a->in[I_XS] : a->out + (size_t)MP * 1024; p.R = (float*)(ws + OFF_R); p.part = (float*)(ws + OFF_PW);
          gemm_phase(lds, p, wv_); }
        GSYNC();
        if (DRY_LN1) { const AP a = ld_args(); unsigned char* ws = a->ws;
          ln_phase((const float*)(ws + OFF_R), a->out, (bf16_t*)(ws + OFF_XB), a->in[I_L1G] + layer * 1024, a->in[I_L1B] + layer * 1024, ALPHA, (const float*)(ws + OFF_PW), wv_); }
        { const AP a = ld_args(); unsigned char* ws = a->ws;
          ln_phase((const float*)(ws + OFF_R), (float*)(ws + OFF_R), (bf16_t*)(ws + OFF_XB), a->in[I_L1G] + layer * 1024, a->in[I_L1B] + layer * 1024, ALPHA, (const float*)(ws + OFF_PW), wv_); }
        GSYNC();
        { const AP a = ld_args(); unsigned char* ws = a->ws;
          PUp p; p.K = 1024; p.lda = 1024; p.ldb = 1024; p.G = G; p.c = bid; p.A = (const bf16_t*)(ws + OFF_XB); p.Bt = (const bf16_t*)(ws + OFF_WUP); p.h = (bf16_t*)(ws + OFF_H);
          for (int rep = 0; rep < REP_UP; ++rep) gemm_phase(lds, p, wv_); }
        GSYNC();
        { const AP a = ld_args(); unsigned char* ws = a->ws;
          PDown p; p.K = 4096; p.lda = 4096; p.ldb = 4096; p.G = G; p.c = bid; p.A = (const bf16_t*)(ws + OFF_H); p.Bt = (const bf16_t*)(ws + OFF_WDOWN); p.R = (float*)(ws + OFF_R); p.part = (float*)(ws + OFF_PD);
          gemm_phase(lds, p, wv_); }
        GSYNC();
        for (int rep = 0; rep < REP_LN2; ++rep) { const AP a = ld_args(); unsigned char* ws = a->ws;
          ln_phase((const float*)(ws + OFF_R), a->out, (bf16_t*)(ws + OFF_XB), a->in[I_L2G] + layer * 1024, a->in[I_L2B] + layer * 1024, 1.0f, (const float*)(ws + OFF_PD), wv_); }
        if (layer == 0) { __syncthreads(); for (int rep = 0; rep < REP_PREP; ++rep) { const AP a = ld_args(); prep_layer(a, 1, (float*)lds_raw, wv_); } GSYNC(); }
    }
}

extern "C" void kernel_launch(void* const* d_in, const int* in_sizes, int n_in, void* d_out, int out_size, void* d_ws, size_t ws_size, hipStream_t stream) {
    constexpr size_t kDynLds = STAGE_BYTES;
    static int grid_blocks = 0;
    if (!grid_blocks) {
        int dev = 0, cus = 0, per_cu = 0;
        hipGetDevice(&dev);
        hipDeviceGetAttribute(&cus, hipDeviceAttributeMultiprocessorCount, dev);
        hipFuncSetAttribute((const void*)fwd_megakernel, hipFuncAttributeMaxDynamicSharedMemorySize, (int)kDynLds);
        hipOccupancyMaxActiveBlocksPerMultiprocessor(&per_cu, (const void*)fwd_megakernel, NTHR, kDynLds);
        if (per_cu < 1) per_cu = 1;
        grid_blocks = cus * per_cu;
        if (grid_blocks > 256) grid_blocks = 256;
        if (ws_size < WS_END || n_in != 36) fprintf(stderr, "kernel_launch: unexpected ws_size %zu (need %zu) or n_in %d\n", ws_size, (size_t)WS_END, n_in);
    }
    (void)hipMemsetAsync((char*)d_ws + OFF_BAR, 0, 256, stream);
    Args a{};
    for (int i = 0; i < 36; ++i) a.in[i] = (const float*)d_in[i];
    a.out = (float*)d_out; a.ws = (unsigned char*)d_ws;
    void* args[] = {&a};
    hipError_t e = hipLaunchCooperativeKernel((const void*)fwd_megakernel, dim3(grid_blocks), dim3(NTHR), args, kDynLds, stream);
    if (e != hipSuccess) fprintf(stderr, "cooperative launch failed: %s (grid %d)\n", hipGetErrorString(e), grid_blocks);
}
```

Before: 2.575 ms.

## Tile gate bytes, halve gate GEMM K, prefetch weight transposes, pin scalars

Several unrelated changes land together. The sigmoid-gate byte buffer now uses a tiled per-wave layout, so writes and the merge epilogue's reads become contiguous 16-byte vectors. The merge epilogue also swaps a divide for a hardware reciprocal. The block-diagonal RG-LRU gate GEMM packs its weights so each 256-column tile needs only K=256, which halves the gate GEMM work. Weight-transpose prep software-pipelines the next tile's global load behind the current tile's LDS transpose. Grid size and block id are forced into scalar registers through opaque asm, and the wave index is read with explicit readfirstlane.

Result: faster. 2.445 ms (-5.1%).

```diff
diff --git a/kernel.hip b/kernel.hip
--- a/kernel.hip
+++ b/kernel.hip
@@ -104,6 +104,8 @@
 __device__ __forceinline__ void unpack8(const u32x4 w, float (&f)[8]) { f[0] = bflo(w.x); f[1] = bfhi(w.x); f[2] = bflo(w.y); f[3] = bfhi(w.y); f[4] = bflo(w.z); f[5] = bfhi(w.z); f[6] = bflo(w.w); f[7] = bfhi(w.w); }
 
 __device__ __forceinline__ int otid(const int wv_) { int t = wv_ * 64 + (int)__builtin_amdgcn_mbcnt_hi(~0u, __builtin_amdgcn_mbcnt_lo(~0u, 0u)); asm volatile("" : "+v"(t)); return t; }
+
+__device__ __forceinline__ int opq(int x) { asm volatile("" : "+s"(x)); return x; }
 
 __device__ __forceinline__ void gbar(unsigned* ctr, unsigned target, const int wv_) {
     asm volatile("s_waitcnt vmcnt(0)" ::: "memory");
@@ -260,19 +262,19 @@
                         bf16_t* dst = (u.pm < 64) ? apack + ((size_t)((cc >> 4) * 1024 + (r >> 4)) * 384 + 128 + (r & 15) * 16 + (cc & 15)) : uss + (size_t)(r - MP) * 512 + cc;
                         *(u32x4*)dst = pack8(acc[ai][bj][m][0], acc[ai][bj][m][1]); } }
         } else {
+            unsigned char* blk = gl8 + ((size_t)(u.pm * 12 + (pn - 12)) << 16) + (size_t)(((wr * 4 + wc) * 64 + fq * 16 + fr) * 128);
 #pragma unroll
             for (int ai = 0; ai < 2; ++ai)
 #pragma unroll
-                for (int m = 0; m < 4; ++m) { const size_t r = (size_t)u.pm * 256 + ai * 128 + wr * 64 + m * 16 + fr;
-#pragma unroll
-                    for (int bj = 0; bj < 2; ++bj) { const int col = (pn - 12) * 256 + bj * 128 + wc * 32 + 8 * fq;
-                        unsigned q[8];
-#pragma unroll
-                        for (int n = 0; n < 2; ++n)
-#pragma unroll
-                            for (int j = 0; j < 4; ++j) { int v = (int)(sigm(acc[ai][bj][m][n][j]) * 256.0f); v = v < 0 ? 0 : (v > 255 ? 255 : v); q[n * 4 + j] = (unsigned)v; }
-                        u32x2 w; w.x = q[0] | (q[1] << 8) | (q[2] << 16) | (q[3] << 24); w.y = q[4] | (q[5] << 8) | (q[6] << 16) | (q[7] << 24);
-                        *(u32x2*)(gl8 + r * 3072 + col) = w; } }
+                for (int m = 0; m < 4; ++m) { u32x4 w;
+#pragma unroll
+                    for (int bj = 0; bj < 2; ++bj)
+#pragma unroll
+                        for (int n = 0; n < 2; ++n) { unsigned pk = 0;
+#pragma unroll
+                            for (int j = 0; j < 4; ++j) { int v = (int)(sigm(acc[ai][bj][m][n][j]) * 256.0f); v = v < 0 ? 0 : (v > 255 ? 255 : v); pk |= (unsigned)v << (8 * j); }
+                            w[bj * 2 + n] = pk; }
+                    *(u32x4*)(blk + (ai * 4 + m) * 16) = w; }
         }
         return true;
     }
@@ -285,8 +287,8 @@
     const bf16_t* A; const bf16_t* Bt;
     const float *gxb, *gab, *lam; float* aout; bf16_t* bxout;
     __device__ __forceinline__ bool next(int i, Unit& u) const { const long L = (long)i * G + c; if (L >= 66 * 4) return false; tile_map((int)L, 66, 4, u.pm, u.pn); u.z = 0; return true; }
-    __device__ __forceinline__ const char* aptr(const Unit& u) const { return (const char*)A + (size_t)u.pm * 256 * 512 * 2; }
-    __device__ __forceinline__ const char* bptr(const Unit& u) const { return (const char*)Bt + (size_t)u.pn * 256 * 512 * 2; }
+    __device__ __forceinline__ const char* aptr(const Unit& u) const { return (const char*)A + (size_t)u.pm * 256 * 512 * 2 + (size_t)(u.pn >> 1) * 512; }
+    __device__ __forceinline__ const char* bptr(const Unit& u) const { return (const char*)Bt + (size_t)u.pn * 256 * 256 * 2; }
     __device__ __forceinline__ bool epi(Acc& acc, const Unit& u, int wr, int wc, int fr, int fq) const {
 #pragma unroll
         for (int n = 0; n < 2; ++n) {
@@ -386,28 +388,31 @@
     __device__ __forceinline__ const char* bptr(const Unit& u) const { return (const char*)wp + ((size_t)u.z * 1024 + (size_t)u.pn * 256) * 512 * 2; }
     __device__ __forceinline__ bool epi(Acc& acc, const Unit& u, int wr, int wc, int fr, int fq) const {
         const int br = u.z;
+        const unsigned char* blk = gl8 + ((size_t)(u.pm * 12 + br * 4 + u.pn) << 16) + (size_t)(((wr * 4 + wc) * 64 + fq * 16 + fr) * 128);
 #pragma unroll
         for (int ai = 0; ai < 2; ++ai)
 #pragma unroll
             for (int m = 0; m < 4; ++m) { const size_t r = (size_t)u.pm * 256 + ai * 128 + wr * 64 + m * 16 + fr;
-#pragma unroll
-                for (int bj = 0; bj < 2; ++bj) { const int col = u.pn * 256 + bj * 128 + wc * 32 + 8 * fq;
-                    const u32x2 qc = *(const u32x2*)(gl8 + r * 3072 + br * 1024 + col);
-                    if (br < 2) {
-                        const u32x2 qn = *(const u32x2*)(gl8 + r * 3072 + (br + 1) * 1024 + col);
+                const u32x4 qc = *(const u32x4*)(blk + (ai * 4 + m) * 16);
+                if (br < 2) {
+                    const u32x4 qn = *(const u32x4*)(blk + 4 * 65536 + (ai * 4 + m) * 16);
+#pragma unroll
+                    for (int bj = 0; bj < 2; ++bj)
+#pragma unroll
+                        for (int n = 0; n < 2; ++n)
+#pragma unroll
+                            for (int j = 0; j < 4; ++j) { const float gc = (float)((qc[bj * 2 + n] >> (8 * j)) & 255u) + 0.5f, gn = (float)((qn[bj * 2 + n] >> (8 * j)) & 255u) + 0.5f;
+                                acc[ai][bj][m][n][j] *= gc * __builtin_amdgcn_rcpf(gn); }
+                } else {
+#pragma unroll
+                    for (int bj = 0; bj < 2; ++bj) { const int col = u.pn * 256 + bj * 128 + wc * 32 + 8 * fq;
+                        f32x4 y0, y1;
 #pragma unroll
                         for (int j = 0; j < 4; ++j) {
-                            const float gc0 = (float)((qc.x >> (8 * j)) & 255u) + 0.5f, gn0 = (float)((qn.x >> (8 * j)) & 255u) + 0.5f;
-                            const float gc1 = (float)((qc.y >> (8 * j)) & 255u) + 0.5f, gn1 = (float)((qn.y >> (8 * j)) & 255u) + 0.5f;
-                            acc[ai][bj][m][0][j] *= gc0 / gn0; acc[ai][bj][m][1][j] *= gc1 / gn1; }
-                    } else {
-                        f32x4 y0, y1;
-#pragma unroll
-                        for (int j = 0; j < 4; ++j) {
-                            y0[j] = acc[ai][bj][m][0][j] * (((float)((qc.x >> (8 * j)) & 255u) + 0.5f) * (1.0f / 256.0f));
-                            y1[j] = acc[ai][bj][m][1][j] * (((float)((qc.y >> (8 * j)) & 255u) + 0.5f) * (1.0f / 256.0f)); }
-                        *(u32x4*)(mb + r * 1024 + col) = pack8(y0, y1);
-                    } } }
+                            y0[j] = acc[ai][bj][m][0][j] * (((float)((qc[bj * 2] >> (8 * j)) & 255u) + 0.5f) * (1.0f / 256.0f));
+                            y1[j] = acc[ai][bj][m][1][j] * (((float)((qc[bj * 2 + 1] >> (8 * j)) & 255u) + 0.5f) * (1.0f / 256.0f)); }
+                        *(u32x4*)(mb + r * 1024 + col) = pack8(y0, y1); }
+                } }
         return br == 2;
     }
 };
@@ -492,25 +497,21 @@
     }
 };
 
-__device__ __forceinline__ void tconv_tile4(const float* W, bf16_t* Wt, int K, int N, int tk, int tn4, float* sm, const int wv_) {
-    const int tid = otid(wv_), r = tid >> 3, c8 = (tid & 7) * 8;
-    const float* src = W + (size_t)(tk * 64 + r) * N + tn4 * 256 + c8;
-    f32x4 v[4][2];
+struct TJob { const float* W; bf16_t* Wt; int K, N, tk, tn4; };
+__device__ __forceinline__ TJob tjob(AP a, int layer, int t) {
+    unsigned char* ws = a->ws; TJob j; int tt;
+    if (t < 384) { tt = t; j.W = a->in[I_WIN] + (size_t)layer * 1024 * 6144; j.Wt = (bf16_t*)(ws + OFF_WIN); j.K = 1024; j.N = 6144; }
+    else if (t < 480) { const int q = (t - 384) / 32; tt = (t - 384) % 32; j.W = a->in[I_PA + q] + (size_t)layer * 512 * 1024; j.Wt = (bf16_t*)(ws + OFF_WP) + (size_t)q * 1024 * 512; j.K = 512; j.N = 1024; }
+    else if (t < 496) { tt = t - 480; j.W = a->in[I_GLW] + (size_t)layer * 512 * 512; j.Wt = (bf16_t*)(ws + OFF_WGLU); j.K = 512; j.N = 512; }
+    else if (t < 560) { tt = t - 496; j.W = a->in[I_WO] + (size_t)layer * 1024 * 1024; j.Wt = (bf16_t*)(ws + OFF_WOUT); j.K = 1024; j.N = 1024; }
+    else if (t < 816) { tt = t - 560; j.W = a->in[I_UP] + (size_t)layer * 1024 * 4096; j.Wt = (bf16_t*)(ws + OFF_WUP); j.K = 1024; j.N = 4096; }
+    else { tt = t - 816; j.W = a->in[I_DN] + (size_t)layer * 4096 * 1024; j.Wt = (bf16_t*)(ws + OFF_WDOWN); j.K = 4096; j.N = 1024; }
+    const int ntn = j.N / 256; j.tk = tt / ntn; j.tn4 = tt % ntn; return j;
+}
+__device__ __forceinline__ void tload(const TJob& j, int tid, f32x4 (&v)[4][2]) {
+    const int r = tid >> 3, c8 = (tid & 7) * 8; const float* src = j.W + (size_t)(j.tk * 64 + r) * j.N + j.tn4 * 256 + c8;
 #pragma unroll
     for (int q = 0; q < 4; ++q) { v[q][0] = *(const f32x4*)(src + q * 64); v[q][1] = *(const f32x4*)(src + q * 64 + 4); }
-#pragma unroll
-    for (int q = 0; q < 4; ++q)
-#pragma unroll
-        for (int j = 0; j < 4; ++j) { sm[q * 4160 + r * 65 + c8 + j] = v[q][0][j]; sm[q * 4160 + r * 65 + c8 + 4 + j] = v[q][1][j]; }
-    __syncthreads();
-    const int n = tid >> 3, k8 = (tid & 7) * 8;
-#pragma unroll
-    for (int q = 0; q < 4; ++q) { const float* t = sm + q * 4160;
-        u32x4 w;
-        w.x = cvt_pk_bf16(t[(k8 + 0) * 65 + n], t[(k8 + 1) * 65 + n]); w.y = cvt_pk_bf16(t[(k8 + 2) * 65 + n], t[(k8 + 3) * 65 + n]);
-        w.z = cvt_pk_bf16(t[(k8 + 4) * 65 + n], t[(k8 + 5) * 65 + n]); w.w = cvt_pk_bf16(t[(k8 + 6) * 65 + n], t[(k8 + 7) * 65 + n]);
-        *(u32x4*)(Wt + (size_t)(tn4 * 256 + q * 64 + n) * K + tk * 64 + k8) = w; }
-    __syncthreads();
 }
 
 __device__ __forceinline__ void abar_pow(const float* are, const float* aim, const float* ldt, int sp, float e, float& pr, float& pi) {
@@ -529,25 +530,37 @@
 __device__ __forceinline__ void prep_layer(AP a, int layer, float* sm, const int wv_) {
     unsigned char* ws = a->ws;
     const int G = gridDim.x;
-    for (int t = blockIdx.x; t < 1072; t += G) {
-        const float* W; bf16_t* Wt; int K, N, tt;
-        if (t < 384) { tt = t; W = a->in[I_WIN] + (size_t)layer * 1024 * 6144; Wt = (bf16_t*)(ws + OFF_WIN); K = 1024; N = 6144; }
-        else if (t < 480) { const int j = (t - 384) / 32; tt = (t - 384) % 32; W = a->in[I_PA + j] + (size_t)layer * 512 * 1024; Wt = (bf16_t*)(ws + OFF_WP) + (size_t)j * 1024 * 512; K = 512; N = 1024; }
-        else if (t < 496) { tt = t - 480; W = a->in[I_GLW] + (size_t)layer * 512 * 512; Wt = (bf16_t*)(ws + OFF_WGLU); K = 512; N = 512; }
-        else if (t < 560) { tt = t - 496; W = a->in[I_WO] + (size_t)layer * 1024 * 1024; Wt = (bf16_t*)(ws + OFF_WOUT); K = 1024; N = 1024; }
-        else if (t < 816) { tt = t - 560; W = a->in[I_UP] + (size_t)layer * 1024 * 4096; Wt = (bf16_t*)(ws + OFF_WUP); K = 1024; N = 4096; }
-        else { tt = t - 816; W = a->in[I_DN] + (size_t)layer * 4096 * 1024; Wt = (bf16_t*)(ws + OFF_WDOWN); K = 4096; N = 1024; }
-        const int ntn = N / 256; tconv_tile4(W, Wt, K, N, tt / ntn, tt % ntn, sm, wv_);
-    }
-    const int gt = blockIdx.x * NTHR + otid(wv_), GT = G * NTHR;
+    {
+        const int tid = otid(wv_), r = tid >> 3, c8 = (tid & 7) * 8, n = tid >> 3, k8 = (tid & 7) * 8;
+        int t = blockIdx.x; f32x4 v[4][2]; TJob j;
+        if (t < 1072) { j = tjob(a, layer, t); tload(j, tid, v); }
+        while (t < 1072) {
+#pragma unroll
+            for (int q = 0; q < 4; ++q)
+#pragma unroll
+                for (int e = 0; e < 4; ++e) { sm[q * 4160 + r * 65 + c8 + e] = v[q][0][e]; sm[q * 4160 + r * 65 + c8 + 4 + e] = v[q][1][e]; }
+            __syncthreads();
+            const TJob cj = j; const int tn = t + G;
+            if (tn < 1072) { j = tjob(a, layer, tn); tload(j, tid, v); }
+#pragma unroll
+            for (int q = 0; q < 4; ++q) { const float* tt = sm + q * 4160;
+                u32x4 w;
+                w.x = cvt_pk_bf16(tt[(k8 + 0) * 65 + n], tt[(k8 + 1) * 65 + n]); w.y = cvt_pk_bf16(tt[(k8 + 2) * 65 + n], tt[(k8 + 3) * 65 + n]);
+                w.z = cvt_pk_bf16(tt[(k8 + 4) * 65 + n], tt[(k8 + 5) * 65 + n]); w.w = cvt_pk_bf16(tt[(k8 + 6) * 65 + n], tt[(k8 + 7) * 65 + n]);
+                *(u32x4*)(cj.Wt + (size_t)(cj.tn4 * 256 + q * 64 + n) * cj.K + cj.tk * 64 + k8) = w; }
+            __syncthreads();
+            t = tn;
+        }
+    }
+    const int GT = G * NTHR;
     {
         bf16_t* wg = (bf16_t*)(ws + OFF_WGATE);
-        for (int idx = gt; idx < 1024 * 64; idx += GT) {
-            const int n = idx >> 6, k0 = (idx & 63) * 8; const int pn = n >> 8, bj = (n >> 7) & 1, ch = pn * 128 + (n & 127), hd = ch >> 6, j = ch & 63;
+        for (int idx = blockIdx.x * NTHR + otid(wv_); idx < 1024 * 32; idx += GT) {
+            const int n = idx >> 5, k0 = (idx & 31) * 8; const int pn = n >> 8, bj = (n >> 7) & 1, ch = pn * 128 + (n & 127), hd = ch >> 6, j = ch & 63;
             u32x4 w = (u32x4){0u, 0u, 0u, 0u};
-            if ((k0 >> 6) == hd) { const float* src = a->in[bj ? I_GAW : I_GXW] + (size_t)layer * 8 * 64 * 64 + (size_t)hd * 4096 + (size_t)(k0 & 63) * 64 + j;
+            if ((pn >> 1) * 4 + (k0 >> 6) == hd) { const float* src = a->in[bj ? I_GAW : I_GXW] + (size_t)layer * 8 * 64 * 64 + (size_t)hd * 4096 + (size_t)(k0 & 63) * 64 + j;
                 w.x = cvt_pk_bf16(src[0], src[64]); w.y = cvt_pk_bf16(src[128], src[192]); w.z = cvt_pk_bf16(src[256], src[320]); w.w = cvt_pk_bf16(src[384], src[448]); }
-            *(u32x4*)(wg + (size_t)n * 512 + k0) = w;
+            *(u32x4*)(wg + (size_t)n * 256 + k0) = w;
         }
     }
     const float* are = a->in[I_SAR] + layer * 2048; const float* aim = a->in[I_SAI] + layer * 2048; const float* ldt = a->in[I_SDT] + layer * 2048;
@@ -555,7 +568,7 @@
     const float* cre = a->in[I_SCR] + layer * 32768; const float* cim = a->in[I_SCI] + layer * 32768;
     {
         bf16_t* w1 = (bf16_t*)(ws + OFF_W1T);
-        for (int idx = gt; idx < 32 * 128 * 32; idx += GT) {
+        for (int idx = blockIdx.x * NTHR + otid(wv_); idx < 32 * 128 * 32; idx += GT) {
             const int g = idx >> 12, n = (idx >> 5) & 127, k0 = (idx & 31) * 8, j = k0 >> 4, c0 = k0 & 15, p = n & 63, part = n >> 6, sp = g * 64 + p;
             float pr, pi, cr, ci; abar_pow(are, aim, ldt, sp, (float)(15 - j), pr, pi); ssm_coef(are, aim, ldt, sp, cr, ci);
             const float qr = pr * cr - pi * ci, qi = pr * ci + pi * cr;
@@ -568,7 +581,7 @@
     }
     {
         bf16_t* wy = (bf16_t*)(ws + OFF_WYT);
-        for (int idx = gt; idx < 32 * 256 * 16; idx += GT) {
+        for (int idx = blockIdx.x * NTHR + otid(wv_); idx < 32 * 256 * 16; idx += GT) {
             const int g = idx >> 12, n = (idx >> 4) & 255, k0 = (idx & 15) * 8, i = n >> 4, c = n & 15, part = k0 >> 6, p0 = k0 & 63;
             float o[8];
 #pragma unroll
@@ -578,7 +591,7 @@
             u32x4 w; w.x = cvt_pk_bf16(o[0], o[1]); w.y = cvt_pk_bf16(o[2], o[3]); w.z = cvt_pk_bf16(o[4], o[5]); w.w = cvt_pk_bf16(o[6], o[7]);
             *(u32x4*)(wy + ((size_t)(g * 256 + n) * 384 + k0)) = w;
         }
-        for (int idx = gt; idx < 32 * 256 * 4; idx += GT) {
+        for (int idx = blockIdx.x * NTHR + otid(wv_); idx < 32 * 256 * 4; idx += GT) {
             const int pq = idx & 3, c2 = (idx >> 2) & 15, c = (idx >> 6) & 15, g = idx >> 10;
             float km[16];
 #pragma unroll
@@ -874,7 +887,7 @@
     cg::grid_group grid = cg::this_grid();
     LAS unsigned char* lds = (LAS unsigned char*)lds_raw;
     const int G = gridDim.x, bid = blockIdx.x;
-    const int wv_ = __builtin_amdgcn_readfirstlane((int)threadIdx.x >> 6);
+    int wv_; { const int tw = (int)threadIdx.x >> 6; asm volatile("v_readfirstlane_b32 %0, %1" : "=s"(wv_) : "v"(tw)); }
 
     for (int rep = 0; rep < REP_PREP; ++rep) { const AP a = ld_args(); prep_layer(a, 0, (float*)lds_raw, wv_); prep_x(a, wv_); }
     grid.sync();
@@ -883,7 +896,7 @@
 #pragma unroll 1
     for (int layer = 0; layer < 2; ++layer) {
         { const AP a = ld_args(); unsigned char* ws = a->ws;
-          PG1 p; p.K = 1024; p.lda = 1024; p.ldb = 1024; p.G = G; p.c = bid; p.A = (const bf16_t*)(ws + OFF_XB); p.Bt = (const bf16_t*)(ws + OFF_WIN);
+          PG1 p; p.K = 1024; p.lda = 1024; p.ldb = 1024; p.G = opq(G); p.c = opq(bid); p.A = (const bf16_t*)(ws + OFF_XB); p.Bt = (const bf16_t*)(ws + OFF_WIN);
           p.xa = (bf16_t*)(ws + OFF_R); p.ya = (bf16_t*)(ws + OFF_YA); p.sb = (bf16_t*)(ws + OFF_R + S17); p.sc = (bf16_t*)(ws + OFF_R + 2 * S17); p.sh = (bf16_t*)(ws + OFF_R + 3 * S17);
           p.apack = (bf16_t*)(ws + OFF_APACK); p.uss = (bf16_t*)(ws + OFF_USS); p.gl8 = ws + OFF_GL8;
           for (int rep = 0; rep < REP_G1; ++rep) gemm_phase(lds, p, wv_); }
@@ -894,41 +907,41 @@
         GSYNC();
         for (int rep = 0; rep < REP_CARRY; ++rep) { const AP a = ld_args(); ssm_carry(a, layer, (float*)lds_raw, wv_); }
         { const AP a = ld_args(); unsigned char* ws = a->ws;
-          PGate p; p.K = 512; p.lda = 512; p.ldb = 512; p.G = G; p.c = bid; p.A = (const bf16_t*)(ws + OFF_XB); p.Bt = (const bf16_t*)(ws + OFF_WGATE);
+          PGate p; p.K = 256; p.lda = 512; p.ldb = 256; p.G = opq(G); p.c = opq(bid); p.A = (const bf16_t*)(ws + OFF_XB); p.Bt = (const bf16_t*)(ws + OFF_WGATE);
           p.gxb = a->in[I_GXB] + layer * 512; p.gab = a->in[I_GAB] + layer * 512; p.lam = a->in[I_LAM] + layer * 512;
           p.aout = (float*)(ws + OFF_R + 2 * S17); p.bxout = (bf16_t*)(ws + OFF_R);
           for (int rep = 0; rep < REP_GATE; ++rep) gemm_phase(lds, p, wv_); }
         for (int rep = 0; rep < REP_SAMPLE; ++rep) if (bid >= 8) { const AP a = ld_args(); ssm_sample(a, layer, (bid - 8) * 8 + wv_, (G - 8) * 8, wv_); }
         GSYNC();
         { const AP a = ld_args(); unsigned char* ws = a->ws;
-          PY p; p.K = 384; p.lda = 384; p.ldb = 384; p.G = G; p.c = bid; p.apack = (const bf16_t*)(ws + OFF_APACK); p.wyt = (const bf16_t*)(ws + OFF_WYT);
+          PY p; p.K = 384; p.lda = 384; p.ldb = 384; p.G = opq(G); p.c = opq(bid); p.apack = (const bf16_t*)(ws + OFF_APACK); p.wyt = (const bf16_t*)(ws + OFF_WYT);
           p.dvec = a->in[I_SD] + layer * 512; p.zc = (bf16_t*)(ws + OFF_XB);
           for (int rep = 0; rep < REP_Y; ++rep) gemm_phase(lds, p, wv_); }
         { const AP a = ld_args(); unsigned char* ws = a->ws;
-          PGlu p; p.K = 512; p.lda = 512; p.ldb = 512; p.G = G; p.c = bid; p.sample = 1; p.A = (const bf16_t*)(ws + OFF_XB); p.As = (const bf16_t*)(ws + OFF_ZCS); p.Bt = (const bf16_t*)(ws + OFF_WGLU);
+          PGlu p; p.K = 512; p.lda = 512; p.ldb = 512; p.G = opq(G); p.c = opq(bid); p.sample = 1; p.A = (const bf16_t*)(ws + OFF_XB); p.As = (const bf16_t*)(ws + OFF_ZCS); p.Bt = (const bf16_t*)(ws + OFF_WGLU);
           p.bias = a->in[I_GLB] + layer * 512; p.out = (bf16_t*)(ws + OFF_XB + S17);
           gemm_phase(lds, p, wv_); }
         { const AP a = ld_args(); lru_apply(a, layer, (bf16_t*)(a->ws + OFF_R), 1, wv_); }
         for (int rep = 0; rep < REP_LOCAL; ++rep) { const AP a = ld_args(); lru_local(a, wv_); }
         GSYNC();
         { const AP a = ld_args(); unsigned char* ws = a->ws;
-          PGlu p; p.K = 512; p.lda = 512; p.ldb = 512; p.G = G; p.c = bid; p.sample = 0; p.A = (const bf16_t*)(ws + OFF_XB); p.As = (const bf16_t*)(ws + OFF_ZCS); p.Bt = (const bf16_t*)(ws + OFF_WGLU);
+          PGlu p; p.K = 512; p.lda = 512; p.ldb = 512; p.G = opq(G); p.c = opq(bid); p.sample = 0; p.A = (const bf16_t*)(ws + OFF_XB); p.As = (const bf16_t*)(ws + OFF_ZCS); p.Bt = (const bf16_t*)(ws + OFF_WGLU);
           p.bias = a->in[I_GLB] + layer * 512; p.out = (bf16_t*)(ws + OFF_XB + S17);
           for (int rep = 0; rep < REP_GLU; ++rep) gemm_phase(lds, p, wv_); }
         { const AP a = ld_args(); unsigned char* ws = a->ws;
-          PMerge p; p.K = 512; p.lda = 512; p.ldb = 512; p.G = G; p.c = bid; p.sample = 1; p.a0 = (const bf16_t*)(ws + OFF_R);
+          PMerge p; p.K = 512; p.lda = 512; p.ldb = 512; p.G = opq(G); p.c = opq(bid); p.sample = 1; p.a0 = (const bf16_t*)(ws + OFF_R);
           p.wp = (const bf16_t*)(ws + OFF_WP); p.gl8 = ws + OFF_GL8; p.mb = (bf16_t*)(ws + OFF_MB);
           gemm_phase(lds, p, wv_); }
         if (DRY_APPLY) { const AP a = ld_args(); lru_apply(a, layer, (bf16_t*)(a->ws + OFF_S), 0, wv_); }
         { const AP a = ld_args(); lru_apply(a, layer, (bf16_t*)(a->ws + OFF_R), 0, wv_); }
         GSYNC();
         { const AP a = ld_args(); unsigned char* ws = a->ws;
-          PMerge p; p.K = 512; p.lda = 512; p.ldb = 512; p.G = G; p.c = bid; p.sample = 0; p.a0 = (const bf16_t*)(ws + OFF_R);
+          PMerge p; p.K = 512; p.lda = 512; p.ldb = 512; p.G = opq(G); p.c = opq(bid); p.sample = 0; p.a0 = (const bf16_t*)(ws + OFF_R);
           p.wp = (const bf16_t*)(ws + OFF_WP); p.gl8 = ws + OFF_GL8; p.mb = (bf16_t*)(ws + OFF_MB);
           for (int rep = 0; rep < REP_MERGE; ++rep) gemm_phase(lds, p, wv_); }
         GSYNC();
         { const AP a = ld_args(); unsigned char* ws = a->ws;
-          PWout p; p.K = 1024; p.lda = 1024; p.ldb = 1024; p.G = G; p.c = bid; p.A = (const bf16_t*)(ws + OFF_MB); p.Bt = (const bf16_t*)(ws + OFF_WOUT);
+          PWout p; p.K = 1024; p.lda = 1024; p.ldb = 1024; p.G = opq(G); p.c = opq(bid); p.A = (const bf16_t*)(ws + OFF_MB); p.Bt = (const bf16_t*)(ws + OFF_WOUT);
           p.xp = layer == 0 ? a->in[I_XP] : a->out; p.xs = layer == 0 ? a->in[I_XS] : a->out + (size_t)MP * 1024; p.R = (float*)(ws + OFF_R); p.part = (float*)(ws + OFF_PW);
           gemm_phase(lds, p, wv_); }
         GSYNC();
@@ -938,11 +951,11 @@
           ln_phase((const float*)(ws + OFF_R), (float*)(ws + OFF_R), (bf16_t*)(ws + OFF_XB), a->in[I_L1G] + layer * 1024, a->in[I_L1B] + layer * 1024, ALPHA, (const float*)(ws + OFF_PW), wv_); }
         GSYNC();
         { const AP a = ld_args(); unsigned char* ws = a->ws;
-          PUp p; p.K = 1024; p.lda = 1024; p.ldb = 1024; p.G = G; p.c = bid; p.A = (const bf16_t*)(ws + OFF_XB); p.Bt = (const bf16_t*)(ws + OFF_WUP); p.h = (bf16_t*)(ws + OFF_H);
+          PUp p; p.K = 1024; p.lda = 1024; p.ldb = 1024; p.G = opq(G); p.c = opq(bid); p.A = (const bf16_t*)(ws + OFF_XB); p.Bt = (const bf16_t*)(ws + OFF_WUP); p.h = (bf16_t*)(ws + OFF_H);
           for (int rep = 0; rep < REP_UP; ++rep) gemm_phase(lds, p, wv_); }
         GSYNC();
         { const AP a = ld_args(); unsigned char* ws = a->ws;
-          PDown p; p.K = 4096; p.lda = 4096; p.ldb = 4096; p.G = G; p.c = bid; p.A = (const bf16_t*)(ws + OFF_H); p.Bt = (const bf16_t*)(ws + OFF_WDOWN); p.R = (float*)(ws + OFF_R); p.part = (float*)(ws + OFF_PD);
+          PDown p; p.K = 4096; p.lda = 4096; p.ldb = 4096; p.G = opq(G); p.c = opq(bid); p.A = (const bf16_t*)(ws + OFF_H); p.Bt = (const bf16_t*)(ws + OFF_WDOWN); p.R = (float*)(ws + OFF_R); p.part = (float*)(ws + OFF_PD);
           gemm_phase(lds, p, wv_); }
         GSYNC();
         for (int rep = 0; rep < REP_LN2; ++rep) { const AP a = ld_args(); unsigned char* ws = a->ws;
```
